# Optimization experiments

Hardware: AMD Instinct MI355X
Metric: run time of the kernel (lower is better)

Reference implementation:

```python
"""Hybrid bidirectional encoder trunk (DEPTH layers) applied to two request groups with shared weights.

Inputs:  x_prompt (BATCH, SEQ, D_MODEL), x_sample (DEC_BATCH, DEC_SEQ, D_MODEL),
         mem_prompt (BATCH, 256, D_MODEL), mem_sample (DEC_BATCH, 256, D_MODEL), plus stacked per-layer weights.
Outputs: (y_prompt (BATCH, SEQ, D_MODEL), y_sample (DEC_BATCH, DEC_SEQ, D_MODEL)).

Per layer:
  h = RMSNorm(x); one combined projection h @ w_in -> [q | k | v | gMLP z | branch gate logits]
  A = GQA(qk-RMSNorm, 2-D axial rotary, bidirectional, swept in 128-query blocks) @ w_attn_o
  S = spatial gating unit (u * (W_s LN(v) + b) over 128-position chunks, 8 channel groups) @ w_sg_o
  x += (sigmoid(g_A) * A + sigmoid(g_S) * S) @ w_out
  x += cross-attention(RMSNorm(x) -> RMSNorm(mem), 4 heads)
  x += FFN: (GELU(dwconv3(h W_a)) * (h W_b)) W_down, h = RMSNorm(x)
Final RMSNorm.
"""
import jax, jax.numpy as jnp
from jax import lax

D_MODEL = 2048
BATCH = 4
SEQ = 2048
DEPTH = 4
DEC_BATCH = 16
DEC_SEQ = 2048

GRID_W = 64
HEAD_DIM = 128
N_HEADS = D_MODEL // HEAD_DIM
N_KV_HEADS = N_HEADS // 4
Q_BLOCK = 128
ROPE_BASE = 10000.0
SG_WIDTH = D_MODEL
SG_GROUPS = 8
SG_CHUNK = 128
N_MEM = 256
X_HEADS = 4
X_HEAD_DIM = D_MODEL // X_HEADS
D_FF = 5632
CONV_W = 3
EPS = 1e-6

Q_COLS = N_HEADS * HEAD_DIM
KV_COLS = N_KV_HEADS * HEAD_DIM
N_IN = Q_COLS + 2 * KV_COLS + 2 * SG_WIDTH + 2 * D_MODEL


def rms_norm(x, g):
    xf = x.astype(jnp.float32)
    y = xf * lax.rsqrt(jnp.mean(xf * xf, axis=-1, keepdims=True) + EPS)
    return (y * g.astype(jnp.float32)).astype(x.dtype)


def layer_norm(x, g, b):
    xf = x.astype(jnp.float32)
    mu = jnp.mean(xf, axis=-1, keepdims=True)
    xc = xf - mu
    y = xc * lax.rsqrt(jnp.mean(xc * xc, axis=-1, keepdims=True) + EPS)
    return (y * g.astype(jnp.float32) + b.astype(jnp.float32)).astype(x.dtype)


def axial_rope_tables(seq_len, dtype):
    rows = seq_len // GRID_W
    t = jnp.arange(rows * GRID_W)
    row = (t // GRID_W).astype(jnp.float32)
    col = (t % GRID_W).astype(jnp.float32)
    quarter = HEAD_DIM // 4
    inv = ROPE_BASE ** (-jnp.arange(quarter, dtype=jnp.float32) / quarter)
    ang_r = row[:, None] * inv[None, :]
    ang_c = col[:, None] * inv[None, :]
    ang = jnp.concatenate([ang_r, ang_r, ang_c, ang_c], axis=-1)
    return jnp.cos(ang).astype(dtype), jnp.sin(ang).astype(dtype)


def apply_rope(x, cos, sin):
    quarter = HEAD_DIM // 4
    x4 = x.reshape(x.shape[:-1] + (2, 2, quarter))
    rot = jnp.stack([-x4[..., 1, :], x4[..., 0, :]], axis=-2).reshape(x.shape)
    return x * cos[None, :, None, :] + rot * sin[None, :, None, :]


def grid_attention(q, k, v):
    B, S = q.shape[0], q.shape[1]
    nb = S // Q_BLOCK
    grp = N_HEADS // N_KV_HEADS
    qb = q.reshape(B, nb, Q_BLOCK, N_KV_HEADS, grp, HEAD_DIM).transpose(1, 0, 2, 3, 4, 5)
    scale = HEAD_DIM ** -0.5

    def block(qi):
        s = jnp.einsum('bqkgd,bskd->bkgqs', qi, k).astype(jnp.float32) * scale
        p = jax.nn.softmax(s, axis=-1).astype(v.dtype)
        return jnp.einsum('bkgqs,bskd->bqkgd', p, v)

    o = lax.map(block, qb)
    return o.transpose(1, 0, 2, 3, 4, 5).reshape(B, S, N_HEADS * HEAD_DIM)


def spatial_gating(z, ln_g, ln_b, w_s, b_s):
    B, S = z.shape[0], z.shape[1]
    u, v = jnp.split(z, 2, axis=-1)
    v = layer_norm(v, ln_g, ln_b)
    nc = S // SG_CHUNK
    cg = SG_WIDTH // SG_GROUPS
    vc = v.reshape(B, nc, SG_CHUNK, SG_GROUPS, cg)
    mixed = jnp.einsum('gpq,bnqgc->bnpgc', w_s, vc) + b_s.T[:, :, None]
    return u * mixed.reshape(B, S, SG_WIDTH)


def memory_attention(h, mem, w_xq, w_xkv, w_xo):
    B, S = h.shape[0], h.shape[1]
    n_mem = mem.shape[1]
    q = (h @ w_xq).reshape(B, S, X_HEADS, X_HEAD_DIM)
    k, v = jnp.split(mem @ w_xkv, 2, axis=-1)
    k = k.reshape(B, n_mem, X_HEADS, X_HEAD_DIM)
    v = v.reshape(B, n_mem, X_HEADS, X_HEAD_DIM)
    s = jnp.einsum('bshd,bnhd->bhsn', q, k).astype(jnp.float32) * (X_HEAD_DIM ** -0.5)
    p = jax.nn.softmax(s, axis=-1).astype(v.dtype)
    o = jnp.einsum('bhsn,bnhd->bshd', p, v).reshape(B, S, D_MODEL)
    return o @ w_xo


def depthwise_conv(a, w, b):
    S = a.shape[1]
    pad = CONV_W // 2
    ap = jnp.pad(a, ((0, 0), (pad, CONV_W - 1 - pad), (0, 0)))
    out = b
    for j in range(CONV_W):
        out = out + ap[:, j:j + S] * w[j]
    return out


def trunk(x, mem, params):
    (norm_mix_g, w_in, q_norm_g, k_norm_g, w_attn_o, sg_norm_g, sg_norm_b,
     w_spatial, b_spatial, w_sg_o, w_out, norm_x_g, norm_mem_g, w_xq, w_xkv,
     w_xo, norm_ffn_g, w_ffn_up, conv_w, conv_b, w_ffn_down, final_norm_g) = params
    B, S = x.shape[0], x.shape[1]
    cos, sin = axial_rope_tables(S, x.dtype)
    splits = [Q_COLS, Q_COLS + KV_COLS, Q_COLS + 2 * KV_COLS, Q_COLS + 2 * KV_COLS + 2 * SG_WIDTH]
    for l in range(DEPTH):
        h = rms_norm(x, norm_mix_g[l])
        q, k, v, z, gates = jnp.split(h @ w_in[l], splits, axis=-1)
        q = apply_rope(rms_norm(q.reshape(B, S, N_HEADS, HEAD_DIM), q_norm_g[l]), cos, sin)
        k = apply_rope(rms_norm(k.reshape(B, S, N_KV_HEADS, HEAD_DIM), k_norm_g[l]), cos, sin)
        v = v.reshape(B, S, N_KV_HEADS, HEAD_DIM)
        branch_a = grid_attention(q, k, v) @ w_attn_o[l]
        branch_s = spatial_gating(jax.nn.gelu(z), sg_norm_g[l], sg_norm_b[l],
                                  w_spatial[l], b_spatial[l]) @ w_sg_o[l]
        g_a, g_s = jnp.split(jax.nn.sigmoid(gates), 2, axis=-1)
        x = x + (g_a * branch_a + g_s * branch_s) @ w_out[l]
        x = x + memory_attention(rms_norm(x, norm_x_g[l]), rms_norm(mem, norm_mem_g[l]),
                                 w_xq[l], w_xkv[l], w_xo[l])
        h = rms_norm(x, norm_ffn_g[l])
        a, b = jnp.split(h @ w_ffn_up[l], 2, axis=-1)
        a = depthwise_conv(a, conv_w[l], conv_b[l])
        x = x + (jax.nn.gelu(a) * b) @ w_ffn_down[l]
    return rms_norm(x, final_norm_g)


def setup_inputs(seed: int = 0) -> dict:
    key = jax.random.key(seed)
    ks = jax.random.split(key, 32)

    def nrm(k, shape, scale):
        return jax.random.normal(k, shape, dtype=jnp.float32) * scale

    def gain(k, shape):
        return 1.0 + nrm(k, shape, 0.02)

    return {
        "x_prompt": nrm(ks[0], (BATCH, SEQ, D_MODEL), 1.0),
        "x_sample": nrm(ks[1], (DEC_BATCH, DEC_SEQ, D_MODEL), 1.0),
        "mem_prompt": nrm(ks[2], (BATCH, N_MEM, D_MODEL), 1.0),
        "mem_sample": nrm(ks[3], (DEC_BATCH, N_MEM, D_MODEL), 1.0),
        "norm_mix_g": gain(ks[4], (DEPTH, D_MODEL)),
        "w_in": nrm(ks[5], (DEPTH, D_MODEL, N_IN), D_MODEL ** -0.5),
        "q_norm_g": gain(ks[6], (DEPTH, HEAD_DIM)),
        "k_norm_g": gain(ks[7], (DEPTH, HEAD_DIM)),
        "w_attn_o": nrm(ks[8], (DEPTH, Q_COLS, D_MODEL), Q_COLS ** -0.5),
        "sg_norm_g": gain(ks[9], (DEPTH, SG_WIDTH)),
        "sg_norm_b": nrm(ks[10], (DEPTH, SG_WIDTH), 0.02),
        "w_spatial": nrm(ks[11], (DEPTH, SG_GROUPS, SG_CHUNK, SG_CHUNK), 0.5 * SG_CHUNK ** -0.5),
        "b_spatial": 1.0 + nrm(ks[12], (DEPTH, SG_GROUPS, SG_CHUNK), 0.02),
        "w_sg_o": nrm(ks[13], (DEPTH, SG_WIDTH, D_MODEL), SG_WIDTH ** -0.5),
        "w_out": nrm(ks[14], (DEPTH, D_MODEL, D_MODEL), D_MODEL ** -0.5),
        "norm_x_g": gain(ks[15], (DEPTH, D_MODEL)),
        "norm_mem_g": gain(ks[16], (DEPTH, D_MODEL)),
        "w_xq": nrm(ks[17], (DEPTH, D_MODEL, D_MODEL), D_MODEL ** -0.5),
        "w_xkv": nrm(ks[18], (DEPTH, D_MODEL, 2 * D_MODEL), D_MODEL ** -0.5),
        "w_xo": nrm(ks[19], (DEPTH, D_MODEL, D_MODEL), D_MODEL ** -0.5),
        "norm_ffn_g": gain(ks[20], (DEPTH, D_MODEL)),
        "w_ffn_up": nrm(ks[21], (DEPTH, D_MODEL, 2 * D_FF), D_MODEL ** -0.5),
        "conv_w": nrm(ks[22], (DEPTH, CONV_W, D_FF), CONV_W ** -0.5),
        "conv_b": nrm(ks[23], (DEPTH, D_FF), 0.02),
        "w_ffn_down": nrm(ks[24], (DEPTH, D_FF, D_MODEL), D_FF ** -0.5),
        "final_norm_g": gain(ks[25], (D_MODEL,)),
    }


def reference(x_prompt, x_sample, mem_prompt, mem_sample, norm_mix_g, w_in, q_norm_g,
              k_norm_g, w_attn_o, sg_norm_g, sg_norm_b, w_spatial, b_spatial, w_sg_o,
              w_out, norm_x_g, norm_mem_g, w_xq, w_xkv, w_xo, norm_ffn_g, w_ffn_up,
              conv_w, conv_b, w_ffn_down, final_norm_g):
    params = (norm_mix_g, w_in, q_norm_g, k_norm_g, w_attn_o, sg_norm_g, sg_norm_b,
              w_spatial, b_spatial, w_sg_o, w_out, norm_x_g, norm_mem_g, w_xq, w_xkv,
              w_xo, norm_ffn_g, w_ffn_up, conv_w, conv_b, w_ffn_down, final_norm_g)
    y_prompt = trunk(x_prompt, mem_prompt, params)
    y_sample = trunk(x_sample, mem_sample, params)
    return (y_prompt, y_sample)
```

## Files before the change

### kernel.hip

```cpp
#include <hip/hip_runtime.h>
#include <hip/hip_bf16.h>
#include <cstdio>
#include <cstdint>

#ifndef ONLY
#define ONLY -1
#endif
#define PH(n) (ONLY < 0 || ONLY == (n))
constexpr int DM = 2048, NB = 20, SEQ = 2048, T = NB * SEQ, DEPTH = 4;
constexpr int NIN = 11264, DFF = 5632, HFF = DFF / 2  , NMEM = 256, MEMROWS = NB * NMEM;
constexpr int C_Q = 0, C_K = 2048, C_V = 2560, C_U = 3072, C_VS = 5120, C_GA = 7168, C_GS = 9216;
constexpr float EPS = 1e-6f;

namespace pg8 {
#define PG8_LAS __attribute__((address_space(3)))
typedef unsigned short bf16_t;
typedef short bf16x8 __attribute__((ext_vector_type(8)));
typedef float f32x4 __attribute__((ext_vector_type(4)));
typedef float f32x2 __attribute__((ext_vector_type(2)));
typedef unsigned u32x4 __attribute__((ext_vector_type(4)));
constexpr int BM = 256, BK = 64, HALF = 128, HTB = HALF * BK * 2, STAGE_BYTES = 8 * HTB, NXCD = 8, WGM = 4;

__host__ __device__ __forceinline__ int lds_byte(int r, int c) { const int st = (r >> 4) * 2 + (c >> 5), rr = r & 15, cc = c & 31, ob = rr * 64 + cc * 2; return st * 1024 + (ob ^ (((ob >> 9) & 1) << 5)); }
__host__ __device__ __forceinline__ void stage_rc(int b, int& R, int& C) { const int st = b / 1024, sb = b % 1024, swz = sb ^ (((sb >> 9) & 1) << 5); R = (st >> 1) * 16 + swz / 64; C = (st & 1) * 32 + (swz % 64) / 2; }
__host__ __device__ __forceinline__ int perm32(int rho) { const int n = rho >> 4, i = rho & 15; return 8 * (i >> 2) + 4 * n + (i & 3); }

struct Unit { int z1, z2, pm, pn; };
struct Gemm { const bf16_t* A; const bf16_t* Bt; int lda, ldb, K; long aS1, aS2, bS1, bS2; long jA = 0, jB = 0; int tj = 0; };
struct Sched {
    int Z2, nM, nN, nwg, G, c, rev;
    __device__ __forceinline__ void init(int Z, int Z2_, int nM_, int nN_, int G_, int c_, int rev_ = 0) { Z2 = Z2_; nM = nM_; nN = nN_; nwg = Z * nM_ * nN_; G = G_; c = c_; rev = rev_; }
    __device__ __forceinline__ bool next(int i, Unit& u) const {
        int nM = this->nM, nN = this->nN, Z2 = this->Z2; asm volatile("" : "+s"(nM), "+s"(nN), "+s"(Z2));
        const long L = (long)i * G + c; if (L >= nwg) return false;
        int wgid = (int)L; { const int q = nwg / NXCD, r = nwg % NXCD, xcd = wgid % NXCD, off = wgid / NXCD; wgid = (xcd < r ? xcd * (q + 1) : r * (q + 1) + (xcd - r) * q) + off; }
        if (rev) wgid = nwg - 1 - wgid;
        const int per = nM * nN, z = wgid / per, rem = wgid - z * per;
        const int nig = WGM * nN, gid = rem / nig, fm = gid * WGM, gsz = (nM - fm) < WGM ? (nM - fm) : WGM, ri = rem - gid * nig;
        u.pm = fm + (ri % gsz); u.pn = ri / gsz; u.z1 = z / Z2; u.z2 = z - u.z1 * Z2; return true;
    }
};
__device__ __forceinline__ const char* a_tile(const Gemm& g, const Unit& u) { return (const char*)(g.A + ((long)u.z1 * g.aS1 + (long)u.z2 * g.aS2 + (long)u.pm * BM * g.lda)); }
__device__ __forceinline__ const char* b_tile(const Gemm& g, const Unit& u) { return (const char*)(g.Bt + ((long)u.z1 * g.bS1 + (long)u.z2 * g.bS2 + (long)u.pn * BM * g.ldb)); }

__device__ __forceinline__ unsigned cvt_pk_bf16(float lo, float hi) { unsigned r; asm volatile("v_cvt_pk_bf16_f32 %0, %1, %2" : "=v"(r) : "v"(lo), "v"(hi)); return r; }
__device__ __forceinline__ float bf_lo(unsigned w) { return __uint_as_float(w << 16); }
__device__ __forceinline__ float bf_hi(unsigned w) { return __uint_as_float(w & 0xffff0000u); }
__device__ __forceinline__ float gelu_t(float x) { const float e = __builtin_amdgcn_exp2f(x * (-2.302208198f - 0.1029432397f * x * x)); return x * __builtin_amdgcn_rcpf(1.0f + e); }
__device__ __forceinline__ float sigm(float x) { return __builtin_amdgcn_rcpf(1.0f + __builtin_amdgcn_exp2f(-1.4426950409f * x)); }
__device__ __forceinline__ f32x2 gelu_t2(f32x2 x) { const f32x2 t = x * x, u = t * (-0.1029432397f) + (-2.302208198f), a = x * u;
    f32x2 e; e.x = __builtin_amdgcn_exp2f(a.x); e.y = __builtin_amdgcn_exp2f(a.y); const f32x2 d = e + 1.0f;
    f32x2 r; r.x = __builtin_amdgcn_rcpf(d.x); r.y = __builtin_amdgcn_rcpf(d.y); return x * r; }
__device__ __forceinline__ f32x2 sigm2(f32x2 x) { const f32x2 a = x * (-1.4426950409f);
    f32x2 e; e.x = __builtin_amdgcn_exp2f(a.x); e.y = __builtin_amdgcn_exp2f(a.y); const f32x2 d = e + 1.0f;
    f32x2 r; r.x = __builtin_amdgcn_rcpf(d.x); r.y = __builtin_amdgcn_rcpf(d.y); return r; }
#define ACT4(v, F) do { const f32x2 _lo = F((f32x2){v[0], v[1]}), _hi = F((f32x2){v[2], v[3]}); v = (f32x4){_lo.x, _lo.y, _hi.x, _hi.y}; } while (0)

__device__ __forceinline__ int lane_id_opq() { int l; asm volatile("v_mbcnt_lo_u32_b32 %0, -1, 0\n\tv_mbcnt_hi_u32_b32 %0, -1, %0" : "=v"(l)); return l; }
__device__ __forceinline__ float shx(float v, int mask, int lane) { return __int_as_float(__builtin_amdgcn_ds_bpermute((lane ^ mask) << 2, __float_as_int(v))); }
typedef f32x4 Acc[2][2][4][2];
#define EPI_ARGS Acc& acc, const Unit& u, int wr, int wc, int fr, int fq, PG8_LAS unsigned char* xl, const float (&pre)[8]

#define PACK8(w, v0, v1) do { w.x = cvt_pk_bf16(v0[0], v0[1]); w.y = cvt_pk_bf16(v0[2], v0[3]); w.z = cvt_pk_bf16(v1[0], v1[1]); w.w = cvt_pk_bf16(v1[2], v1[3]); } while (0)
#define MUL8(v0, v1, g) do { v0[0] *= bf_lo(g.x); v0[1] *= bf_hi(g.x); v0[2] *= bf_lo(g.y); v0[3] *= bf_hi(g.y); v1[0] *= bf_lo(g.z); v1[1] *= bf_hi(g.z); v1[2] *= bf_lo(g.w); v1[3] *= bf_hi(g.w); } while (0)
#define ADD8(v0, v1, g) do { v0[0] += bf_lo(g.x); v0[1] += bf_hi(g.x); v0[2] += bf_lo(g.y); v0[3] += bf_hi(g.y); v1[0] += bf_lo(g.z); v1[1] += bf_hi(g.z); v1[2] += bf_lo(g.w); v1[3] += bf_hi(g.w); } while (0)
#define ROW_RS8(rs, stats, row0) do { f32x4 _a[2][4], _b[2][4]; \
    _Pragma("unroll") for (int ai = 0; ai < 2; ++ai) _Pragma("unroll") for (int m = 0; m < 4; ++m) { const float* _p = (stats) + (size_t)((row0) + ai * HALF + m * 16) * 8; _a[ai][m] = *(const f32x4*)_p; _b[ai][m] = *(const f32x4*)(_p + 4); } \
    _Pragma("unroll") for (int ai = 0; ai < 2; ++ai) _Pragma("unroll") for (int m = 0; m < 4; ++m) \
        rs[ai][m] = 1.0f / sqrtf(((_a[ai][m][0] + _a[ai][m][1]) + (_a[ai][m][2] + _a[ai][m][3]) + (_b[ai][m][0] + _b[ai][m][1]) + (_b[ai][m][2] + _b[ai][m][3])) * (1.0f / 2048.0f) + 1e-6f); } while (0)
__device__ __forceinline__ void gate2(f32x2& a, f32x2& s, float k) { const f32x2 ta = a * k, ts = s * k;
    f32x2 ea, es; ea.x = __builtin_amdgcn_exp2f(ta.x); ea.y = __builtin_amdgcn_exp2f(ta.y); es.x = __builtin_amdgcn_exp2f(ts.x); es.y = __builtin_amdgcn_exp2f(ts.y);
    const f32x2 da = ea + 1.0f, ds = es + 1.0f;
    f32x2 ra, rs; ra.x = __builtin_amdgcn_rcpf(da.x); ra.y = __builtin_amdgcn_rcpf(da.y); rs.x = __builtin_amdgcn_rcpf(ds.x); rs.y = __builtin_amdgcn_rcpf(ds.y);
    a = ds * ra; s = rs; }
#define GATE4(a, s, k) do { f32x2 _al = {a[0], a[1]}, _ah = {a[2], a[3]}, _sl = {s[0], s[1]}, _sh = {s[2], s[3]}; gate2(_al, _sl, k); gate2(_ah, _sh, k); \
    a = (f32x4){_al.x, _al.y, _ah.x, _ah.y}; s = (f32x4){_sl.x, _sl.y, _sh.x, _sh.y}; } while (0)
template <int MODE, bool PRE_ = false> struct EpiBf16 {
    static constexpr bool MID = false, PERM = true, PRE = PRE_;
    bf16_t* C; int ldc; long cS1, cS2; const float* stats;
    float* lnst; int pn0 = 0;
    __device__ __forceinline__ const float* pre_base(const Unit& u) const { return stats + (size_t)u.pm * BM; }
    __device__ __forceinline__ void operator()(EPI_ARGS) const {
        const int pn = u.pn + pn0;
        int act = 0; if (MODE == 1) act = pn < 20 ? 0 : (pn < 28 ? 1 : 2);
        const bool lnrows = (MODE == 1) && pn >= 20 && pn < 28;
        char* ub = (char*)(C + (long)u.z1 * cS1 + (long)u.z2 * cS2 + (long)u.pm * BM * ldc + pn * BM);
        const unsigned lo = (unsigned)((wr * 64 + fr) * ldc + wc * 32 + 8 * fq) * 2u;
        float rs[2][4];
        if (PRE) {
#pragma unroll
            for (int ai = 0; ai < 2; ++ai)
#pragma unroll
                for (int m = 0; m < 4; ++m) rs[ai][m] = pre[ai * 4 + m]; }
        else if (stats) ROW_RS8(rs, stats, u.pm * BM + wr * 64 + fr);
        else {
#pragma unroll
            for (int ai = 0; ai < 2; ++ai)
#pragma unroll
                for (int m = 0; m < 4; ++m) rs[ai][m] = 1.0f; }
        if (MODE == 1 && act == 2) {
            char* g0 = (char*)(C + (long)u.pm * BM * ldc + C_GA + 128 * (pn - 28));
#pragma unroll
            for (int ai = 0; ai < 2; ++ai)
#pragma unroll
                for (int m = 0; m < 4; ++m) { char* rb = g0 + (size_t)(ai * HALF + m * 16) * ldc * 2;
                    f32x4 a0 = acc[ai][0][m][0], a1 = acc[ai][0][m][1], s0 = acc[ai][1][m][0], s1 = acc[ai][1][m][1]; const float kk = rs[ai][m] * (-1.4426950409f);
                    GATE4(a0, s0, kk); GATE4(a1, s1, kk);
                    asm volatile("s_nop 0" : "+v"(s0), "+v"(s1));
                    { u32x4 w; PACK8(w, a0, a1); *(u32x4*)(rb + lo) = w; }
                    { u32x4 w; PACK8(w, s0, s1); *(u32x4*)(rb + lo + (C_GS - C_GA) * 2) = w; } }
            return; }
#pragma unroll
        for (int ai = 0; ai < 2; ++ai)
#pragma unroll
            for (int m = 0; m < 4; ++m) { char* rb = ub + (size_t)(ai * HALF + m * 16) * ldc * 2;
                float s1 = 0.f, s2 = 0.f;
#pragma unroll
                for (int bj = 0; bj < 2; ++bj) { f32x4 v0 = acc[ai][bj][m][0] * rs[ai][m], v1 = acc[ai][bj][m][1] * rs[ai][m];
                    if (act == 1) { ACT4(v0, gelu_t2); ACT4(v1, gelu_t2); }
                    else if (act == 2) { ACT4(v0, sigm2); ACT4(v1, sigm2); }
                    u32x4 w; PACK8(w, v0, v1);
                    *(u32x4*)(rb + lo + bj * 256) = w;
                    if (MODE == 1 && lnrows) { const f32x4 t = v0 + v1, q = v0 * v0 + v1 * v1; s1 += (t[0] + t[1]) + (t[2] + t[3]); s2 += (q[0] + q[1]) + (q[2] + q[3]); } }
                if (MODE == 1 && lnrows) { const int ln = fq * 16 + fr; s1 += shx(s1, 16, ln); s1 += shx(s1, 32, ln); s2 += shx(s2, 16, ln); s2 += shx(s2, 32, ln);
                    if (fq == 0) ((PG8_LAS f32x2*)xl)[(ai * HALF + wr * 64 + m * 16 + fr) * 4 + wc] = (f32x2){s1, s2}; } }
        if (MODE == 1 && lnrows) {
            asm volatile("s_waitcnt lgkmcnt(0)" ::: "memory"); __builtin_amdgcn_s_barrier(); asm volatile("" ::: "memory");
            if (fq == 0) {
#pragma unroll
                for (int ai = 0; ai < 2; ++ai) { const int r = ai * HALF + wr * 64 + wc * 16 + fr; const PG8_LAS f32x2* q = (const PG8_LAS f32x2*)xl + r * 4;
                    const f32x2 a = q[0], b = q[1], c = q[2], d = q[3];
                    *(f32x2*)(lnst + ((size_t)(u.pm * BM + r) * 8 + (pn - 20)) * 2) = (f32x2){(a.x + b.x) + (c.x + d.x), (a.y + b.y) + (c.y + d.y)}; } }
        }
    }
};
struct EpiRes {
    static constexpr bool MID = false, PERM = true, PRE = false;
    bf16_t* XB; int ldc; long cS1; float* stats; int rows_per_z;
    __device__ __forceinline__ void operator()(EPI_ARGS) const {
        char* ub = (char*)(XB + (long)u.z1 * cS1 + (long)u.pm * BM * ldc + u.pn * BM);
        const unsigned lo = (unsigned)((wr * 64 + fr) * ldc + wc * 32 + 8 * fq) * 2u;
        PG8_LAS float* XS = (PG8_LAS float*)xl;
        const int ln = fq * 16 + fr;
        u32x4 xq[2][4][2];
#pragma unroll
        for (int ai = 0; ai < 2; ++ai)
#pragma unroll
            for (int m = 0; m < 4; ++m)
#pragma unroll
                for (int bj = 0; bj < 2; ++bj) xq[ai][m][bj] = *(const u32x4*)(ub + (size_t)(ai * HALF + m * 16) * ldc * 2 + lo + bj * 256);
        asm volatile("" ::: "memory");
#pragma unroll
        for (int ai = 0; ai < 2; ++ai)
#pragma unroll
            for (int m = 0; m < 4; ++m) { float ss = 0.f;
#pragma unroll
                for (int bj = 0; bj < 2; ++bj) { f32x4 v0 = acc[ai][bj][m][0], v1 = acc[ai][bj][m][1];
                    ADD8(v0, v1, xq[ai][m][bj]);
                    u32x4 w; PACK8(w, v0, v1); *(u32x4*)(ub + (size_t)(ai * HALF + m * 16) * ldc * 2 + lo + bj * 256) = w;
                    ss += (v0[0] * v0[0] + v0[1] * v0[1]) + (v0[2] * v0[2] + v0[3] * v0[3]) + (v1[0] * v1[0] + v1[1] * v1[1]) + (v1[2] * v1[2] + v1[3] * v1[3]); }
                ss += shx(ss, 16, ln); ss += shx(ss, 32, ln); if (fq == 0) XS[(ai * HALF + wr * 64 + m * 16 + fr) * 4 + wc] = ss; }
        asm volatile("s_waitcnt lgkmcnt(0)" ::: "memory"); __builtin_amdgcn_s_barrier(); asm volatile("" ::: "memory");
        if (fq == 0) {
#pragma unroll
            for (int ai = 0; ai < 2; ++ai) { const int r = ai * HALF + wr * 64 + wc * 16 + fr; const f32x4 q = *(const PG8_LAS f32x4*)(XS + r * 4);
                stats[((size_t)u.z1 * rows_per_z + u.pm * BM + r) * 8 + u.pn] = (q[0] + q[1]) + (q[2] + q[3]); } }
    }
};
template <bool FIRST> struct EpiMix {
    static constexpr bool MID = false, PERM = true, PRE = false;
    const bf16_t* G; bf16_t* O; int ld;
    __device__ __forceinline__ void operator()(EPI_ARGS) const {
        const long uo = (long)u.pm * BM * ld + u.pn * BM;
        const char* gb = (const char*)(G + uo); char* ob = (char*)(O + uo);
        const unsigned lo = (unsigned)((wr * 64 + fr) * ld + wc * 32 + 8 * fq) * 2u;
#pragma unroll
        for (int ai = 0; ai < 2; ++ai) {
            u32x4 gq[4][2], oq[4][2];
#pragma unroll
            for (int m = 0; m < 4; ++m)
#pragma unroll
                for (int bj = 0; bj < 2; ++bj) { const size_t ro = (size_t)(ai * HALF + m * 16) * ld * 2; gq[m][bj] = *(const u32x4*)(gb + ro + lo + bj * 256); if (!FIRST) oq[m][bj] = *(const u32x4*)(ob + ro + lo + bj * 256); }
            asm volatile("" ::: "memory");
#pragma unroll
            for (int m = 0; m < 4; ++m)
#pragma unroll
                for (int bj = 0; bj < 2; ++bj) { const size_t ro = (size_t)(ai * HALF + m * 16) * ld * 2;
                    f32x4 v0 = acc[ai][bj][m][0], v1 = acc[ai][bj][m][1];
                    MUL8(v0, v1, gq[m][bj]);
                    if (!FIRST) ADD8(v0, v1, oq[m][bj]);
                    u32x4 w; PACK8(w, v0, v1);
                    *(u32x4*)(ob + ro + lo + bj * 256) = w; }
            asm volatile("" ::: "memory"); }
    }
};
struct EpiMixF {
    static constexpr bool MID = true, PERM = true, PRE = false;
    const bf16_t* GA; const bf16_t* GS; bf16_t* O; int ld;
    __device__ __forceinline__ void mid(Acc& acc, const Unit& u, int wr, int wc, int fr, int fq) const {
        const char* ab = (const char*)(GA + ((long)u.pm * BM * ld + u.pn * BM));
        const unsigned lo = (unsigned)((wr * 64 + fr) * ld + wc * 32 + 8 * fq) * 2u;
#pragma unroll
        for (int ai = 0; ai < 2; ++ai) {
            u32x4 aq[4][2];
#pragma unroll
            for (int m = 0; m < 4; ++m)
#pragma unroll
                for (int bj = 0; bj < 2; ++bj) aq[m][bj] = *(const u32x4*)(ab + (size_t)(ai * HALF + m * 16) * ld * 2 + lo + bj * 256);
            asm volatile("" ::: "memory");
#pragma unroll
            for (int m = 0; m < 4; ++m)
#pragma unroll
                for (int bj = 0; bj < 2; ++bj) MUL8(acc[ai][bj][m][0], acc[ai][bj][m][1], aq[m][bj]);
            asm volatile("" ::: "memory"); }
    }
    __device__ __forceinline__ void operator()(EPI_ARGS) const {
        const long uo = (long)u.pm * BM * ld + u.pn * BM;
        const char* gb = (const char*)(GS + uo); char* ob = (char*)(O + uo);
        const unsigned lo = (unsigned)((wr * 64 + fr) * ld + wc * 32 + 8 * fq) * 2u;
#pragma unroll
        for (int ai = 0; ai < 2; ++ai) {
            u32x4 gq[4][2];
#pragma unroll
            for (int m = 0; m < 4; ++m)
#pragma unroll
                for (int bj = 0; bj < 2; ++bj) { const size_t ro = (size_t)(ai * HALF + m * 16) * ld * 2; gq[m][bj] = *(const u32x4*)(gb + ro + lo + bj * 256); }
            asm volatile("" ::: "memory");
#pragma unroll
            for (int m = 0; m < 4; ++m)
#pragma unroll
                for (int bj = 0; bj < 2; ++bj) { const size_t ro = (size_t)(ai * HALF + m * 16) * ld * 2;
                    f32x4 v0 = acc[ai][bj][m][0], v1 = acc[ai][bj][m][1];
                    MUL8(v0, v1, gq[m][bj]);
                    u32x4 w; PACK8(w, v0, v1);
                    *(u32x4*)(ob + ro + lo + bj * 256) = w; }
            asm volatile("" ::: "memory"); }
    }
};
struct EpiSpatial {
    static constexpr bool MID = false, PERM = true, PRE = false;
    bf16_t* U; int ld; const float* bs;
    __device__ __forceinline__ void operator()(EPI_ARGS) const {
        char* ub = (char*)(U + (long)u.z1 * BM * ld + u.z2 * BM);
        const unsigned lo = (unsigned)((wr * 64 + fr) * ld + wc * 32 + 8 * fq) * 2u;
        const float* bp = bs + u.z2 * 128 + wr * 64;
        u32x4 uq[2][4][2]; float bq[4];
#pragma unroll
        for (int m = 0; m < 4; ++m) bq[m] = bp[m * 16 + fr];
#pragma unroll
        for (int ai = 0; ai < 2; ++ai)
#pragma unroll
            for (int m = 0; m < 4; ++m)
#pragma unroll
                for (int bj = 0; bj < 2; ++bj) uq[ai][m][bj] = *(const u32x4*)(ub + (size_t)(ai * HALF + m * 16) * ld * 2 + lo + bj * 256);
        asm volatile("" ::: "memory");
#pragma unroll
        for (int ai = 0; ai < 2; ++ai)
#pragma unroll
            for (int m = 0; m < 4; ++m)
#pragma unroll
                for (int bj = 0; bj < 2; ++bj) {
                    const u32x4 q = uq[ai][m][bj];
                    f32x4 u0 = (f32x4){bf_lo(q.x), bf_hi(q.x), bf_lo(q.y), bf_hi(q.y)}, u1 = (f32x4){bf_lo(q.z), bf_hi(q.z), bf_lo(q.w), bf_hi(q.w)};
                    ACT4(u0, gelu_t2); ACT4(u1, gelu_t2);
                    const f32x4 v0 = (acc[ai][bj][m][0] + bq[m]) * u0, v1 = (acc[ai][bj][m][1] + bq[m]) * u1;
                    u32x4 w; PACK8(w, v0, v1);
                    *(u32x4*)(ub + (size_t)(ai * HALF + m * 16) * ld * 2 + lo + bj * 256) = w; }
    }
};
#define DPP_SHR1 0x111
#define DPP_SHL1 0x101
#define DPP_ROR1 0x121
#define DPP_ROR15 0x12F
#define DPPI(old, src, ctrl) ((unsigned)__builtin_amdgcn_update_dpp((int)(old), (int)(src), ctrl, 0xF, 0xF, false))
struct EpiConv {
    static constexpr bool MID = false, PERM = true, PRE = true;
    __device__ __forceinline__ const float* pre_base(const Unit& u) const { return stats + (size_t)u.pm * BM; }
    const bf16_t* A; bf16_t* O; int ld; const float* stats; const float* cw; const float* cb;
    __device__ __forceinline__ void operator()(EPI_ARGS) const {
        {
#pragma unroll
          for (int ai = 0; ai < 2; ++ai)
#pragma unroll
            for (int m = 0; m < 4; ++m)
#pragma unroll
                for (int bj = 0; bj < 2; ++bj) { acc[ai][bj][m][0] *= pre[ai * 4 + m]; acc[ai][bj][m][1] *= pre[ai * 4 + m]; } }
        const long uo = (long)u.pm * BM * ld + u.pn * BM;
        const char* ab = (const char*)(A + uo); char* ob = (char*)(O + uo);
        const int ld2 = ld * 2;
        const unsigned lo = (unsigned)((wr * 64 + fr) * ld + wc * 32 + 8 * fq) * 2u;
        const unsigned loe = (unsigned)((wr * 64) * ld + wc * 32 + 8 * fq) * 2u;
        const int pm8 = u.pm & 7;
#pragma unroll
        for (int bj = 0; bj < 2; ++bj) {
            const float* pp = cw + u.pn * BM + bj * HALF + wc * 32 + 8 * fq; const float* pb = cb + u.pn * BM + bj * HALF + wc * 32 + 8 * fq;
            const f32x4 w0a = *(const f32x4*)pp, w0b = *(const f32x4*)(pp + 4), w1a = *(const f32x4*)(pp + ld), w1b = *(const f32x4*)(pp + ld + 4),
                        w2a = *(const f32x4*)(pp + 2 * ld), w2b = *(const f32x4*)(pp + 2 * ld + 4), cba = *(const f32x4*)pb, cbb = *(const f32x4*)(pb + 4);
#pragma unroll
            for (int ai = 0; ai < 2; ++ai) {
                const bool tz = (pm8 == 0) && (ai == 0) && (wr == 0), bz = (pm8 == 7) && (ai == 1) && (wr == 1);
                u32x4 qc[4], et, eb;
#pragma unroll
                for (int m = 0; m < 4; ++m) qc[m] = *(const u32x4*)(ab + (size_t)(ai * HALF + m * 16) * ld2 + lo + bj * 256);
                et = *(const u32x4*)(ab + (long)(ai * HALF + (tz ? 0 : -1)) * ld2 + loe + bj * 256);
                eb = *(const u32x4*)(ab + (long)(ai * HALF + (bz ? 63 : 64)) * ld2 + loe + bj * 256);
                asm volatile("" ::: "memory");
                if (tz) et = (u32x4){0u, 0u, 0u, 0u};
                if (bz) eb = (u32x4){0u, 0u, 0u, 0u};
#pragma unroll
                for (int m = 0; m < 4; ++m) {
                    u32x4 zp, zn; const u32x4 zc = qc[m];
#pragma unroll
                    for (int d = 0; d < 4; ++d) {
                        const unsigned X = (m == 0) ? et[d] : DPPI(0, qc[m > 0 ? m - 1 : 0][d], DPP_ROR1);
                        zp[d] = DPPI(X, zc[d], DPP_SHR1);
                        const unsigned Y = (m == 3) ? eb[d] : DPPI(0, qc[m < 3 ? m + 1 : 3][d], DPP_ROR15);
                        zn[d] = DPPI(Y, zc[d], DPP_SHL1); }
#define UNP4(lo4, hi4, QQ) const f32x4 lo4 = (f32x4){bf_lo(QQ.x), bf_hi(QQ.x), bf_lo(QQ.y), bf_hi(QQ.y)}, hi4 = (f32x4){bf_lo(QQ.z), bf_hi(QQ.z), bf_lo(QQ.w), bf_hi(QQ.w)}
                    UNP4(pl, ph, zp); UNP4(cl, ch, zc); UNP4(nl, nh, zn);
#undef UNP4
                    f32x4 c0 = cba + w0a * pl + w1a * cl + w2a * nl, c1 = cbb + w0b * ph + w1b * ch + w2b * nh;
                    ACT4(c0, gelu_t2); ACT4(c1, gelu_t2);
                    const f32x4 v0 = acc[ai][bj][m][0] * c0, v1 = acc[ai][bj][m][1] * c1;
                    u32x4 w; PACK8(w, v0, v1);
                    *(u32x4*)(ob + (size_t)(ai * HALF + m * 16) * ld2 + lo + bj * 256) = w; }
                asm volatile("" ::: "memory"); }
        }
    }
};
struct EpiUp {
    static constexpr bool MID = false, PERM = true, PRE = true;
    bf16_t* O; int ldo; const float* stats; const float* cw; const float* cb; float* EA; float* EB;
    __device__ __forceinline__ const float* pre_base(const Unit& u) const { return stats + (size_t)u.pm * BM; }
    __device__ __forceinline__ void operator()(EPI_ARGS) const {
#pragma unroll
        for (int ai = 0; ai < 2; ++ai)
#pragma unroll
            for (int m = 0; m < 4; ++m)
#pragma unroll
                for (int bj = 0; bj < 2; ++bj) { acc[ai][bj][m][0] *= pre[ai * 4 + m]; acc[ai][bj][m][1] *= pre[ai * 4 + m]; }
        const int ch0 = u.pn * HALF + wc * 32 + 8 * fq;
        const float* pp = cw + ch0; const float* pb = cb + ch0;
        const f32x4 w0a = *(const f32x4*)pp, w0b = *(const f32x4*)(pp + 4), w1a = *(const f32x4*)(pp + ldo), w1b = *(const f32x4*)(pp + ldo + 4),
                    w2a = *(const f32x4*)(pp + 2 * ldo), w2b = *(const f32x4*)(pp + 2 * ldo + 4), cba = *(const f32x4*)pb, cbb = *(const f32x4*)(pb + 4);
        PG8_LAS float* E = (PG8_LAS float*)xl;
        const int cl = wc * 32 + 8 * fq;
#pragma unroll
        for (int ai = 0; ai < 2; ++ai) { const int blk = ai * 2 + wr;
            if (fr == 0)  { *(PG8_LAS f32x4*)(E + (blk * 2 + 0) * HALF + cl) = acc[ai][0][0][0]; *(PG8_LAS f32x4*)(E + (blk * 2 + 0) * HALF + cl + 4) = acc[ai][0][0][1]; }
            if (fr == 15) { *(PG8_LAS f32x4*)(E + (blk * 2 + 1) * HALF + cl) = acc[ai][0][3][0]; *(PG8_LAS f32x4*)(E + (blk * 2 + 1) * HALF + cl + 4) = acc[ai][0][3][1]; } }
        asm volatile("s_waitcnt lgkmcnt(0)" ::: "memory"); __builtin_amdgcn_s_barrier(); asm volatile("" ::: "memory");
        char* ob = (char*)(O + (long)u.pm * BM * ldo + ch0);
        const unsigned lo = (unsigned)((wr * 64 + fr) * ldo) * 2u;
#define DPPF(old, src, ctrl) __uint_as_float((unsigned)__builtin_amdgcn_update_dpp((int)__float_as_uint(old), (int)__float_as_uint(src), ctrl, 0xF, 0xF, false))
#pragma unroll
        for (int ai = 0; ai < 2; ++ai) { const int blk = ai * 2 + wr;
            f32x4 et0 = (f32x4){0.f, 0.f, 0.f, 0.f}, et1 = et0, eb0 = et0, eb1 = et0;
            if (blk > 0) { et0 = *(const PG8_LAS f32x4*)(E + ((blk - 1) * 2 + 1) * HALF + cl); et1 = *(const PG8_LAS f32x4*)(E + ((blk - 1) * 2 + 1) * HALF + cl + 4); }
            if (blk < 3) { eb0 = *(const PG8_LAS f32x4*)(E + ((blk + 1) * 2 + 0) * HALF + cl); eb1 = *(const PG8_LAS f32x4*)(E + ((blk + 1) * 2 + 0) * HALF + cl + 4); }
#pragma unroll
            for (int m = 0; m < 4; ++m) {
                const f32x4 c0 = acc[ai][0][m][0], c1 = acc[ai][0][m][1]; f32x4 p0, p1, n0, n1;
#pragma unroll
                for (int e = 0; e < 4; ++e) {
                    const float X0 = (m == 0) ? et0[e] : DPPF(0.f, acc[ai][0][m > 0 ? m - 1 : 0][0][e], DPP_ROR1), X1 = (m == 0) ? et1[e] : DPPF(0.f, acc[ai][0][m > 0 ? m - 1 : 0][1][e], DPP_ROR1);
                    p0[e] = DPPF(X0, c0[e], DPP_SHR1); p1[e] = DPPF(X1, c1[e], DPP_SHR1);
                    const float Y0 = (m == 3) ? eb0[e] : DPPF(0.f, acc[ai][0][m < 3 ? m + 1 : 3][0][e], DPP_ROR15), Y1 = (m == 3) ? eb1[e] : DPPF(0.f, acc[ai][0][m < 3 ? m + 1 : 3][1][e], DPP_ROR15);
                    n0[e] = DPPF(Y0, c0[e], DPP_SHL1); n1[e] = DPPF(Y1, c1[e], DPP_SHL1); }
                f32x4 g0 = cba + w0a * p0 + w1a * c0 + w2a * n0, g1 = cbb + w0b * p1 + w1b * c1 + w2b * n1;
                ACT4(g0, gelu_t2); ACT4(g1, gelu_t2);
                const f32x4 v0 = acc[ai][1][m][0] * g0, v1 = acc[ai][1][m][1] * g1;
                u32x4 w; PACK8(w, v0, v1);
                *(u32x4*)(ob + (size_t)(ai * HALF + m * 16) * ldo * 2 + lo) = w; } }
#undef DPPF
        if (wr == 0 && fr < 2) { float* ea = EA + ((size_t)u.pm * 4 + fr) * ldo + ch0; *(f32x4*)ea = acc[0][0][0][0]; *(f32x4*)(ea + 4) = acc[0][0][0][1];
            if (fr == 0) { float* eb = EB + ((size_t)u.pm * 2 + 0) * ldo + ch0; *(f32x4*)eb = acc[0][1][0][0]; *(f32x4*)(eb + 4) = acc[0][1][0][1]; } }
        if (wr == 1 && fr >= 14) { float* ea = EA + ((size_t)u.pm * 4 + 2 + (fr - 14)) * ldo + ch0; *(f32x4*)ea = acc[1][0][3][0]; *(f32x4*)(ea + 4) = acc[1][0][3][1];
            if (fr == 15) { float* eb = EB + ((size_t)u.pm * 2 + 1) * ldo + ch0; *(f32x4*)eb = acc[1][1][3][0]; *(f32x4*)(eb + 4) = acc[1][1][3][1]; } }
    }
};
struct EpiSoftmax {
    static constexpr bool MID = false, PERM = true, PRE = false;
    bf16_t* P; int ldc; long cS1; float sc2; const float* stats; int rows_per_z;
    __device__ __forceinline__ void operator()(EPI_ARGS) const {
        PG8_LAS f32x2* X = (PG8_LAS f32x2*)xl;
        float mw[2][4], rsr[2][4]; const int ln = fq * 16 + fr;
        ROW_RS8(rsr, stats, u.z1 * rows_per_z + u.pm * BM + wr * 64 + fr);
#pragma unroll
        for (int ai = 0; ai < 2; ++ai)
#pragma unroll
            for (int m = 0; m < 4; ++m) {
                float mx = -3.0e38f; const float rsc = sc2 * rsr[ai][m];
#pragma unroll
                for (int bj = 0; bj < 2; ++bj)
#pragma unroll
                    for (int n = 0; n < 2; ++n)
#pragma unroll
                        for (int e = 0; e < 4; ++e) { const float v = acc[ai][bj][m][n][e] * rsc; acc[ai][bj][m][n][e] = v; mx = fmaxf(mx, v); }
                mx = fmaxf(mx, shx(mx, 16, ln)); mx = fmaxf(mx, shx(mx, 32, ln));
                float s = 0.f;
#pragma unroll
                for (int bj = 0; bj < 2; ++bj)
#pragma unroll
                    for (int n = 0; n < 2; ++n)
#pragma unroll
                        for (int e = 0; e < 4; ++e) { const float p = __builtin_amdgcn_exp2f(acc[ai][bj][m][n][e] - mx); acc[ai][bj][m][n][e] = p; s += p; }
                s += shx(s, 16, ln); s += shx(s, 32, ln);
                mw[ai][m] = mx;
                if (fq == 0) X[(ai * HALF + wr * 64 + m * 16 + fr) * 4 + wc] = (f32x2){mx, s};
            }
        asm volatile("s_waitcnt lgkmcnt(0)" ::: "memory"); __builtin_amdgcn_s_barrier(); asm volatile("" ::: "memory");
        char* ub = (char*)(P + (long)u.z1 * cS1 + (long)u.pm * BM * ldc + u.pn * BM);
        const unsigned lo = (unsigned)((wr * 64 + fr) * ldc + wc * 32 + 8 * fq) * 2u;
#pragma unroll
        for (int ai = 0; ai < 2; ++ai)
#pragma unroll
            for (int m = 0; m < 4; ++m) { const int r = ai * HALF + wr * 64 + m * 16 + fr;
                const f32x2 a = X[r * 4 + 0], b = X[r * 4 + 1], c = X[r * 4 + 2], d = X[r * 4 + 3];
                const float mt = fmaxf(fmaxf(a.x, b.x), fmaxf(c.x, d.x));
                const float l = a.y * __builtin_amdgcn_exp2f(a.x - mt) + b.y * __builtin_amdgcn_exp2f(b.x - mt) + c.y * __builtin_amdgcn_exp2f(c.x - mt) + d.y * __builtin_amdgcn_exp2f(d.x - mt);
                const float f = __builtin_amdgcn_exp2f(mw[ai][m] - mt) / l;
                char* rb = ub + (size_t)(ai * HALF + m * 16) * ldc * 2;
#pragma unroll
                for (int bj = 0; bj < 2; ++bj) { const f32x4 v0 = acc[ai][bj][m][0] * f, v1 = acc[ai][bj][m][1] * f; u32x4 w; PACK8(w, v0, v1);
                    *(u32x4*)(rb + lo + bj * 256) = w; } }
    }
};

template <class Epi>
__device__ __forceinline__ void gemm_phase(PG8_LAS unsigned char* lds, PG8_LAS unsigned char* xl, const Gemm g, const Sched& S, const Epi& E, const int wid) {
    const int lane = lane_id_opq(), tid = wid * 64 + lane;
    const int wr = wid >> 2, wc = wid & 3, fr = lane & 15, fq = lane >> 4;
    const int K = g.K, nt = K / BK;
    unsigned voffA[2], voffB[2];
#pragma unroll
    for (int i = 0; i < 2; ++i) { int R, C; stage_rc(tid * 16 + i * 8192, R, C); const int Rb = Epi::PERM ? ((R & ~31) + perm32(R & 31)) : R;
        voffA[i] = (unsigned)(R * g.lda + C) * 2u; voffB[i] = (unsigned)(Rb * g.ldb + C) * 2u; }
    const size_t kstep = (size_t)(BK * 2);
    const size_t hstepA = (size_t)HALF * g.lda * 2, hstepB = (size_t)HALF * g.ldb * 2;
    const unsigned ldsw = (unsigned)wid * 1024u;
    const int aoff = lds_byte(wr * 64 + fr, fq * 8), boff = lds_byte(wc * 32 + fr, fq * 8);
#define PG8_SA(b, h) (((b) * 2 + (h)) * HTB)
#define PG8_SB(b, h) ((4 + (b) * 2 + (h)) * HTB)
#define PG8_STAGE(bufoff, gbase, voff) do { _Pragma("unroll") for (int _i = 0; _i < 2; ++_i) \
        __builtin_amdgcn_global_load_lds((const unsigned*)((const char*)(gbase) + (voff)[_i]), (PG8_LAS unsigned*)(lds + (bufoff) + ldsw + _i * 8192), 16, 0, 0); } while (0)
#define PG8_LDA(dst, b, h) do { _Pragma("unroll") for (int m = 0; m < 4; ++m) _Pragma("unroll") for (int k = 0; k < 2; ++k) dst[m][k] = *(const PG8_LAS bf16x8*)(lds + PG8_SA(b, h) + aoff + m * 2048 + k * 1024); } while (0)
#define PG8_LDB(dst, b, h) do { _Pragma("unroll") for (int n = 0; n < 2; ++n) _Pragma("unroll") for (int k = 0; k < 2; ++k) dst[n][k] = *(const PG8_LAS bf16x8*)(lds + PG8_SB(b, h) + boff + n * 2048 + k * 1024); } while (0)
#define PG8_MMA(ai, bj, At, Bt) do { __builtin_amdgcn_s_setprio(1); _Pragma("unroll") for (int m = 0; m < 4; ++m) _Pragma("unroll") for (int n = 0; n < 2; ++n) _Pragma("unroll") for (int k = 0; k < 2; ++k) \
        acc[ai][bj][m][n] = __builtin_amdgcn_mfma_f32_16x16x32_bf16(Bt[n][k], At[m][k], acc[ai][bj][m][n], 0, 0, 0); __builtin_amdgcn_s_setprio(0); } while (0)
#define PG8_WAIT_V(n) asm volatile("s_waitcnt vmcnt(" #n ")" ::: "memory")
#define PG8_WAIT_L(n) asm volatile("s_waitcnt lgkmcnt(" #n ")" ::: "memory")
#define PG8_BAR __builtin_amdgcn_s_barrier()
#define PG8_SCHED __builtin_amdgcn_sched_barrier(0)
    Unit cur, nxt; int ui = 0;
    if (!S.next(0, cur)) return;
    Acc acc;
#pragma unroll
    for (int a = 0; a < 2; ++a)
#pragma unroll
        for (int b = 0; b < 2; ++b)
#pragma unroll
            for (int m = 0; m < 4; ++m)
#pragma unroll
                for (int n = 0; n < 2; ++n) acc[a][b][m][n] = (f32x4){0.f, 0.f, 0.f, 0.f};
    bf16x8 At[4][2], B0[2][2], B1[2][2];
    float prc[8];
#pragma unroll
    for (int k = 0; k < 8; ++k) prc[k] = 1.0f;
    if constexpr (Epi::PRE) { const float* pb = E.pre_base(cur) + wr * 64 + fr;
#pragma unroll
        for (int k = 0; k < 8; ++k) prc[k] = pb[(k >> 2) * HALF + (k & 3) * 16]; }
    const char* cA = a_tile(g, cur); const char* cB = b_tile(g, cur);
    PG8_STAGE(PG8_SB(0, 0), cB, voffB); PG8_STAGE(PG8_SB(0, 1), cB + hstepB, voffB); PG8_STAGE(PG8_SA(0, 0), cA, voffA); PG8_STAGE(PG8_SA(0, 1), cA + hstepA, voffA);
    if (wr == 1) PG8_BAR;
    PG8_WAIT_V(2); PG8_BAR;
    PG8_STAGE(PG8_SB(1, 0), cB + kstep, voffB); PG8_STAGE(PG8_SA(1, 0), cA + kstep, voffA); PG8_STAGE(PG8_SB(1, 1), cB + hstepB + kstep, voffB);
    PG8_WAIT_V(6); PG8_BAR;
    for (;;) {
        const bool has_next = S.next(ui + 1, nxt);
        const char* nA = has_next ? a_tile(g, nxt) : cA; const char* nB = has_next ? b_tile(g, nxt) : cB;
        for (int t = 0; t < nt; t += 2) {
            const bool last = (t == nt - 2);
            long j1 = 0, ja2 = 0, jb2 = 0;
            if constexpr (Epi::MID) {
                if (t == g.tj) { const int lnM = lane_id_opq(); E.mid(acc, cur, wr, wc, lnM & 15, lnM >> 4); }
                if (t >= g.tj) j1 = g.jA;
                if (t + 2 >= g.tj) { ja2 = g.jA; jb2 = g.jB; } }
            const char* a1 = cA + (size_t)(t + 1) * kstep + j1;
            const char* a2 = last ? nA : cA + (size_t)(t + 2) * kstep + ja2; const char* b2 = last ? nB : cB + (size_t)(t + 2) * kstep + jb2;
            const char* a3 = a2 + kstep; const char* b3 = b2 + kstep;
            PG8_LDB(B0, 0, 0); PG8_LDB(B1, 0, 1); PG8_SCHED; PG8_LDA(At, 0, 0); PG8_STAGE(PG8_SA(1, 1), a1 + hstepA, voffA);
            PG8_WAIT_V(8); PG8_WAIT_L(0); PG8_BAR; PG8_MMA(0, 0, At, B0); PG8_MMA(0, 1, At, B1); PG8_BAR; PG8_SCHED;
            PG8_LDA(At, 0, 1); PG8_STAGE(PG8_SB(0, 0), b2, voffB); PG8_STAGE(PG8_SB(0, 1), b2 + hstepB, voffB); PG8_STAGE(PG8_SA(0, 0), a2, voffA);
            PG8_WAIT_V(8); PG8_WAIT_L(0); PG8_BAR; PG8_MMA(1, 0, At, B0); PG8_MMA(1, 1, At, B1); PG8_BAR; PG8_SCHED;
            PG8_LDB(B0, 1, 0); PG8_LDB(B1, 1, 1); PG8_SCHED; PG8_LDA(At, 1, 0); PG8_STAGE(PG8_SA(0, 1), a2 + hstepA, voffA);
            PG8_WAIT_V(8); PG8_WAIT_L(0); PG8_BAR; PG8_MMA(0, 0, At, B0); PG8_MMA(0, 1, At, B1); PG8_BAR; PG8_SCHED;
            PG8_LDA(At, 1, 1); PG8_STAGE(PG8_SB(1, 0), b3, voffB); PG8_STAGE(PG8_SB(1, 1), b3 + hstepB, voffB); PG8_STAGE(PG8_SA(1, 0), a3, voffA);
            PG8_WAIT_V(8); PG8_WAIT_L(0); PG8_BAR; PG8_MMA(1, 0, At, B0); PG8_MMA(1, 1, At, B1); PG8_BAR; PG8_SCHED;
        }
        if (wr == 0) PG8_BAR;
        { const int lnE = lane_id_opq(); const int frE = lnE & 15, fqE = lnE >> 4;
          float prn[8];
#pragma unroll
          for (int k = 0; k < 8; ++k) prn[k] = 1.0f;
          if constexpr (Epi::PRE) { if (has_next) { const float* pb = E.pre_base(nxt) + wr * 64 + frE;
#pragma unroll
              for (int k = 0; k < 8; ++k) prn[k] = pb[(k >> 2) * HALF + (k & 3) * 16]; } }
          E(acc, cur, wr, wc, frE, fqE, xl, prc);
          if constexpr (Epi::PRE) {
#pragma unroll
              for (int k = 0; k < 8; ++k) prc[k] = prn[k]; } }
        if (!has_next) break;
#pragma unroll
        for (int a = 0; a < 2; ++a)
#pragma unroll
            for (int b = 0; b < 2; ++b)
#pragma unroll
                for (int m = 0; m < 4; ++m)
#pragma unroll
                    for (int n = 0; n < 2; ++n) acc[a][b][m][n] = (f32x4){0.f, 0.f, 0.f, 0.f};
        cur = nxt; cA = nA; cB = nB; ++ui;
        if (wr == 1) PG8_BAR;
    }
    PG8_WAIT_V(0);
    PG8_BAR;
#undef PG8_SA
#undef PG8_SB
#undef PG8_STAGE
#undef PG8_LDA
#undef PG8_LDB
#undef PG8_MMA
#undef PG8_WAIT_V
#undef PG8_WAIT_L
#undef PG8_BAR
#undef PG8_SCHED
}
}

namespace attn {
using bf16x8 = __attribute__((ext_vector_type(8))) short;
using s16x4  = __attribute__((ext_vector_type(4))) short;
using f32x16 = __attribute__((ext_vector_type(16))) float;
using u32x4  = __attribute__((ext_vector_type(4))) unsigned;
typedef unsigned short bf16_t;
constexpr int D = 128, NW = 8, QBLK = 32, KVBLK = 64;
constexpr float SCALE = 0.088388347648318440f;
constexpr float THR = 8.f;
constexpr int LD = NIN;
constexpr int NBUF = 3;
constexpr size_t SHM_V = KVBLK * D * 2, SHM_K = KVBLK * D * 2, SHM_WS = NBUF * (SHM_V + SHM_K), SHM_OST = 0;
constexpr int OST_STRIDE = 272, OST_WAVE = 32 * OST_STRIDE;
constexpr size_t SHM_ATTN = SHM_WS + NW * 64 * 4;
static_assert(NW * OST_WAVE <= SHM_WS, "O staging fits inside the ring");
#define KSWZ(row, colB) ((row) * 256 + ((colB) ^ (((row) & 7) << 4)))
#define SBAR() __builtin_amdgcn_sched_barrier(0)
__device__ __forceinline__ int crow(int r, int hi) { return (r & 3) + 8 * (r >> 2) + 4 * hi; }
__device__ __forceinline__ unsigned cvtpk(float lo, float hi) { unsigned r; asm volatile("v_cvt_pk_bf16_f32 %0, %1, %2" : "=v"(r) : "v"(lo), "v"(hi)); return r; }
__device__ __forceinline__ bf16x8 ld8(const bf16_t* p) { return *reinterpret_cast<const bf16x8*>(p); }

__device__ __forceinline__ float fadd_s(float a, float b) { float r; asm("v_add_f32 %0, %1, %2" : "=v"(r) : "v"(a), "v"(b)); return r; }
__device__ __forceinline__ void expHalf(f32x16& p0) {
#pragma unroll
  for (int r = 0; r < 16; ++r) p0[r] = __builtin_amdgcn_exp2f(p0[r]);
}
__device__ __forceinline__ void finishSM(f32x16& p0, f32x16& p1, float& l_reg, bf16x8& pa0, bf16x8& pa1, bf16x8& pa2, bf16x8& pa3) {
#pragma unroll
  for (int r = 0; r < 16; ++r) p1[r] = __builtin_amdgcn_exp2f(p1[r]);
  asm volatile("s_nop 0" : "+v"(p1));
  float s0 = fadd_s(p0[0], p0[1]), s1 = fadd_s(p0[2], p0[3]), s2 = fadd_s(p0[4], p0[5]), s3 = fadd_s(p0[6], p0[7]);
#pragma unroll
  for (int r = 8; r < 16; r += 4) { s0 = fadd_s(s0, p0[r]); s1 = fadd_s(s1, p0[r + 1]); s2 = fadd_s(s2, p0[r + 2]); s3 = fadd_s(s3, p0[r + 3]); }
#pragma unroll
  for (int r = 0; r < 16; r += 4) { s0 = fadd_s(s0, p1[r]); s1 = fadd_s(s1, p1[r + 1]); s2 = fadd_s(s2, p1[r + 2]); s3 = fadd_s(s3, p1[r + 3]); }
  l_reg = fadd_s(l_reg, fadd_s(fadd_s(s0, s1), fadd_s(s2, s3)));
#define PK4(P, BASE, OUT) do { unsigned a0 = cvtpk(P[BASE + 0], P[BASE + 1]), a1 = cvtpk(P[BASE + 2], P[BASE + 3]);   \
    unsigned b0 = cvtpk(P[BASE + 4], P[BASE + 5]), b1 = cvtpk(P[BASE + 6], P[BASE + 7]);                              \
    asm volatile("s_nop 1" : "+v"(a0), "+v"(a1), "+v"(b0), "+v"(b1));     \
    auto r0 = __builtin_amdgcn_permlane32_swap(a0, b0, false, false); auto r1 = __builtin_amdgcn_permlane32_swap(a1, b1, false, false); \
    u32x4 w = {r0[0], r1[0], r0[1], r1[1]}; OUT = *reinterpret_cast<bf16x8*>(&w); } while (0)
  PK4(p0, 0, pa0); PK4(p0, 8, pa1); PK4(p1, 0, pa2); PK4(p1, 8, pa3);
#undef PK4
}
__device__ __forceinline__ void qkt(f32x16& p0, f32x16& p1, const bf16_t* Ks, const bf16x8* qr, int r32, int hi) {
  p0 = f32x16{}; p1 = f32x16{};
#pragma unroll
  for (int d0 = 0; d0 < 8; ++d0) { int cb = (d0 * 16 + hi * 8) * 2;
    bf16x8 b0 = *reinterpret_cast<const bf16x8*>((const char*)Ks + KSWZ(r32, cb));
    bf16x8 b1 = *reinterpret_cast<const bf16x8*>((const char*)Ks + KSWZ(32 + r32, cb));
    p0 = __builtin_amdgcn_mfma_f32_32x32x16_bf16(b0, qr[d0], p0, 0, 0, 0);
    p1 = __builtin_amdgcn_mfma_f32_32x32x16_bf16(b1, qr[d0], p1, 0, 0, 0); }
}
__device__ __forceinline__ int v_st(int k, int c) { const int kk = (k & ~0xC) | ((k & 4) << 1) | ((k & 8) >> 1); return ((kk >> 3) * 4 + (c >> 5)) * 512 + ((kk & 7) * 32 + (c & 31)) * 2; }
__device__ __forceinline__ int v_rd_base(int lane) { return ((lane & 3) << 3) | (((lane >> 2) & 3) << 6) | (((lane >> 4) & 1) << 5) | (((lane >> 5) & 1) << 8); }
constexpr int v_rd_off(int d0, int ks, int half) { return d0 * 512 + ks * 4096 + half * 2048; }
template <int OFF> __device__ __forceinline__ s16x4 tr_read(int vb) {
  s16x4 r; asm volatile("ds_read_b64_tr_b16 %0, %1 offset:%2" : "=&v"(r) : "v"(vb), "i"(OFF) : "memory"); return r;
}
template <int D0> __device__ __forceinline__ void pv_one(f32x16& od, int vb, bf16x8 pa0, bf16x8 pa1, bf16x8 pa2, bf16x8 pa3) {
  const s16x4 l0 = tr_read<v_rd_off(D0, 0, 0)>(vb), h0 = tr_read<v_rd_off(D0, 0, 1)>(vb), l1 = tr_read<v_rd_off(D0, 1, 0)>(vb), h1 = tr_read<v_rd_off(D0, 1, 1)>(vb);
  const s16x4 l2 = tr_read<v_rd_off(D0, 2, 0)>(vb), h2 = tr_read<v_rd_off(D0, 2, 1)>(vb), l3 = tr_read<v_rd_off(D0, 3, 0)>(vb), h3 = tr_read<v_rd_off(D0, 3, 1)>(vb);
  asm volatile("s_waitcnt lgkmcnt(0)" ::: "memory"); SBAR();
#define PK(L, H) (bf16x8){L[0], L[1], L[2], L[3], H[0], H[1], H[2], H[3]}
  od = __builtin_amdgcn_mfma_f32_32x32x16_bf16(pa0, PK(l0, h0), od, 0, 0, 0);
  od = __builtin_amdgcn_mfma_f32_32x32x16_bf16(pa1, PK(l1, h1), od, 0, 0, 0);
  od = __builtin_amdgcn_mfma_f32_32x32x16_bf16(pa2, PK(l2, h2), od, 0, 0, 0);
  od = __builtin_amdgcn_mfma_f32_32x32x16_bf16(pa3, PK(l3, h3), od, 0, 0, 0);
#undef PK
}
__device__ __forceinline__ void pv_d0(f32x16* o, int vb, bf16x8 pa0, bf16x8 pa1, bf16x8 pa2, bf16x8 pa3) {
  pv_one<0>(o[0], vb, pa0, pa1, pa2, pa3); pv_one<1>(o[1], vb, pa0, pa1, pa2, pa3); pv_one<2>(o[2], vb, pa0, pa1, pa2, pa3); pv_one<3>(o[3], vb, pa0, pa1, pa2, pa3);
}
__device__ __forceinline__ void attn_dense_body(const bf16_t* Qb, const bf16_t* __restrict__ Kh, const bf16_t* __restrict__ Vh, bf16_t* Ob, int seq, char* lds, const int wid,
                                                const float* __restrict__ qg, const float* __restrict__ rope, int t0) {
  const int lane = pg8::lane_id_opq(), tid = wid * 64 + lane;
  const int r32 = lane & 31, hi = lane >> 5;
  bf16_t* V_lds = (bf16_t*)lds; bf16_t* K_lds = (bf16_t*)(lds + NBUF * SHM_V);
  float* ws = (float*)(lds + SHM_WS) + wid * 64; float* li_l = ws;
  float l_reg = 0; f32x16 o[4] = {}; bf16x8 qr[8];
  const bf16_t* Qw = Qb + (long)(wid * QBLK + r32) * LD + hi * 8;
#pragma unroll
  for (int d0 = 0; d0 < 8; ++d0) qr[d0] = ld8(Qw + d0 * 16);
  {
    float y[8][8]; float ss = 0.f;
#pragma unroll
    for (int d0 = 0; d0 < 8; ++d0) { const u32x4 w = __builtin_bit_cast(u32x4, qr[d0]);
      y[d0][0] = __uint_as_float(w.x << 16); y[d0][1] = __uint_as_float(w.x & 0xffff0000u); y[d0][2] = __uint_as_float(w.y << 16); y[d0][3] = __uint_as_float(w.y & 0xffff0000u);
      y[d0][4] = __uint_as_float(w.z << 16); y[d0][5] = __uint_as_float(w.z & 0xffff0000u); y[d0][6] = __uint_as_float(w.w << 16); y[d0][7] = __uint_as_float(w.w & 0xffff0000u);
#pragma unroll
      for (int e = 0; e < 8; ++e) ss += y[d0][e] * y[d0][e]; }
    { auto rr = __builtin_amdgcn_permlane32_swap(__float_as_uint(ss), __float_as_uint(ss), false, false); ss = __uint_as_float(rr[0]) + __uint_as_float(rr[1]); }
    const float rs = (SCALE * 1.4426950408889634f) / sqrtf(ss * (1.f / 128.f) + 1e-6f);
#pragma unroll
    for (int d0 = 0; d0 < 8; ++d0) { const float* gp = qg + d0 * 16 + hi * 8;
#pragma unroll
      for (int e = 0; e < 8; ++e) y[d0][e] *= rs * gp[e]; }
    const int t = t0 + wid * QBLK + r32;
#pragma unroll
    for (int a = 0; a < 2; ++a) {
      const float* cp = rope + (size_t)((a ? (t & 63) : (t >> 6)) * 32 + hi * 8) * 2;
#pragma unroll
      for (int h1 = 0; h1 < 2; ++h1) {
        float c[8], sn[8];
#pragma unroll
        for (int e = 0; e < 8; ++e) { c[e] = cp[(h1 * 16 + e) * 2]; sn[e] = cp[(h1 * 16 + e) * 2 + 1]; }
        const int dA = a * 4 + h1, dB = dA + 2;
#pragma unroll
        for (int e = 0; e < 8; ++e) { const float xa = y[dA][e], xb = y[dB][e]; y[dA][e] = xa * c[e] - xb * sn[e]; y[dB][e] = xb * c[e] + xa * sn[e]; }
      } }
#pragma unroll
    for (int d0 = 0; d0 < 8; ++d0) { u32x4 w = {cvtpk(y[d0][0], y[d0][1]), cvtpk(y[d0][2], y[d0][3]), cvtpk(y[d0][4], y[d0][5]), cvtpk(y[d0][6], y[d0][7])}; qr[d0] = __builtin_bit_cast(bf16x8, w); }
  }
  const int sr = tid >> 4, sc = (tid & 15) * 8, vst0 = v_st(sr, sc), vst1 = v_st(32 + sr, sc);
  const int vb0 = (int)(uintptr_t)V_lds + v_rd_base(lane);
  struct { bf16x8 vs0, vs1, ks0, ks1; } sr_[1];
#define SLOAD(i, k0) do { sr_[i].vs0 = ld8(&Vh[(long)((k0) + sr) * LD + sc]); sr_[i].vs1 = ld8(&Vh[(long)((k0) + 32 + sr) * LD + sc]); \
    sr_[i].ks0 = ld8(&Kh[(long)((k0) + sr) * LD + sc]); sr_[i].ks1 = ld8(&Kh[(long)((k0) + 32 + sr) * LD + sc]); } while (0)
#define SWRITE(off, i) do { *(bf16x8*)((char*)V_lds + (off) + vst0) = sr_[i].vs0;          \
    *(bf16x8*)((char*)V_lds + (off) + vst1) = sr_[i].vs1; int kc = sc * 2;               \
    *(bf16x8*)((char*)K_lds + (off) + KSWZ(sr, kc)) = sr_[i].ks0;                       \
    *(bf16x8*)((char*)K_lds + (off) + KSWZ(32 + sr, kc)) = sr_[i].ks1; } while (0)
#define SWAIT() asm volatile("s_waitcnt vmcnt(0)" ::: "memory")
  f32x16 pA0, pA1, pB0, pB1; bf16x8 pa0, pa1, pa2, pa3; const int NT = seq / KVBLK;
  if (wid >= 4) __builtin_amdgcn_s_setprio(1);
  SLOAD(0, 0); SWAIT(); SWRITE(0, 0);
  SLOAD(0, KVBLK); SWAIT(); SWRITE((int)SHM_V, 0); __syncthreads();
  qkt(pA0, pA1, K_lds, qr, r32, hi); expHalf(pA0);
  int o0 = 0, o1 = (int)SHM_V, o2 = 2 * (int)SHM_V;
#define STEP(PC0, PC1, PN0, PN1, jj, DO_QKT, DO_LOAD) do { \
    SBAR(); if (DO_QKT) qkt(PN0, PN1, (bf16_t*)((char*)K_lds + o1), qr, r32, hi); \
    finishSM(PC0, PC1, l_reg, pa0, pa1, pa2, pa3); SBAR(); \
    if (DO_LOAD) SLOAD(0, ((jj) + 2) * KVBLK); SBAR(); \
    pv_d0(o, vb0 + o0, pa0, pa1, pa2, pa3); if (DO_QKT) expHalf(PN0); \
    if (DO_LOAD) { SWAIT(); SWRITE(o2, 0); } \
    __syncthreads(); \
    { const int t_ = o0; o0 = o1; o1 = o2; o2 = t_; } } while (0)
  int j = 0;
  for (; j + 3 < NT; j += 2) { STEP(pA0, pA1, pB0, pB1, j, true, true); STEP(pB0, pB1, pA0, pA1, j + 1, true, true); }
  STEP(pA0, pA1, pB0, pB1, j, true, false);
  STEP(pB0, pB1, pA0, pA1, j + 1, false, false);
#undef STEP
  __builtin_amdgcn_s_setprio(0);
  { auto rr = __builtin_amdgcn_permlane32_swap(__float_as_uint(l_reg), __float_as_uint(l_reg), false, false); l_reg = __uint_as_float(rr[0]) + __uint_as_float(rr[1]); }
  if (hi == 0) li_l[r32] = l_reg; asm volatile("s_waitcnt lgkmcnt(0)" ::: "memory");
  float rli[16];
#pragma unroll
  for (int r = 0; r < 16; ++r) rli[r] = __builtin_amdgcn_rcpf(li_l[crow(r, hi)]);
  char* stg = lds + SHM_OST + wid * OST_WAVE;
#pragma unroll
  for (int r = 0; r < 16; ++r) { const int orow = crow(r, hi);
#pragma unroll
    for (int d0 = 0; d0 < 4; ++d0) { const float v = o[d0][r] * rli[r]; const unsigned w = cvtpk(v, v); *(bf16_t*)(stg + orow * OST_STRIDE + (d0 * 32 + r32) * 2) = (bf16_t)(w & 0xffffu); } }
  asm volatile("s_waitcnt lgkmcnt(0)" ::: "memory");
  bf16_t* Ow = Ob + (long)(wid * QBLK) * LD;
#pragma unroll
  for (int i = 0; i < 8; ++i) { const int c = i * 64 + lane, row = c >> 4, ch = c & 15; const u32x4 v = *(const u32x4*)(stg + row * OST_STRIDE + ch * 16); *(u32x4*)(Ow + (long)row * LD + ch * 8) = v; }
  asm volatile("s_waitcnt lgkmcnt(0)" ::: "memory");
  __syncthreads();
#undef SLOAD
#undef SWRITE
#undef SWAIT
}
#undef KSWZ
#undef SBAR
}

constexpr size_t MiB = 1u << 20;
constexpr size_t WS_CTL = 0, CTL_ZERO_BYTES = 1 * MiB;
constexpr size_t WS_ROPE = 1 * MiB;
constexpr size_t WS_STATS = 2 * MiB;
constexpr size_t WS_W = 4 * MiB;
constexpr size_t W_IN_T = WS_W;
constexpr size_t W_AO_T = W_IN_T + (size_t)NIN * DM * 2;
constexpr size_t W_SO_T = W_AO_T + (size_t)DM * DM * 2;
constexpr size_t W_OUT_T = W_SO_T + (size_t)DM * DM * 2;
constexpr size_t W_XQ_B = W_OUT_T + (size_t)DM * DM * 2;
constexpr size_t W_XKV_T = W_XQ_B + (size_t)DM * DM * 2;
constexpr size_t W_XO_T = W_XKV_T + (size_t)2 * DM * DM * 2;
constexpr size_t W_UP_T = W_XO_T + (size_t)DM * DM * 2;
constexpr size_t W_DN_T = W_UP_T + (size_t)2 * DFF * DM * 2;
constexpr size_t W_SBLK = W_DN_T + (size_t)DM * DFF * 2;
constexpr size_t WS_WEND = W_SBLK + (size_t)8 * 256 * 256 * 2;
constexpr size_t WS_H = 172 * MiB;
constexpr size_t WS_MEMN = WS_H + (size_t)T * DM * 2;
constexpr size_t WS_KV = WS_MEMN + (size_t)MEMROWS * DM * 2;
constexpr size_t WS_QKT = WS_KV + (size_t)MEMROWS * 2 * DM * 2;
constexpr size_t WS_VWT = WS_QKT + (size_t)NB * 1024 * DM * 2;
constexpr size_t WS_P = WS_VWT + (size_t)NB * 1024 * DM * 2;
constexpr size_t WS_BIG = WS_P + (size_t)T * 1024 * 2;
constexpr size_t WS_END = WS_BIG + (size_t)T * NIN * 2;
static_assert(WS_WEND <= WS_H, "weights fit below H");
constexpr int CW_BAR = 4096;

constexpr int RING_OFF = 0, RING_BYTES = 131072;
constexpr int XCH_OFF = 131072;
constexpr int MISC_OFF = 139264;
constexpr int LDS_BYTES = 147456;
static_assert(attn::SHM_ATTN <= MISC_OFF, "attention LDS fits");

#define GAS __attribute__((address_space(1)))
#define LAS __attribute__((address_space(3)))
typedef unsigned short bf16;
typedef unsigned v4u __attribute__((ext_vector_type(4)));
typedef float f32x4 __attribute__((ext_vector_type(4)));
typedef float f32x2 __attribute__((ext_vector_type(2)));
typedef GAS unsigned gu32;
#define RLX_AGENT __ATOMIC_RELAXED, __HIP_MEMORY_SCOPE_AGENT
#define LDS_WAIT() asm volatile("s_waitcnt lgkmcnt(0)" ::: "memory")
#define VM_WAIT() asm volatile("s_waitcnt vmcnt(0)" ::: "memory")
__device__ __forceinline__ unsigned f2bf(float f) { unsigned u = __builtin_bit_cast(unsigned, f); return (u + 0x7fffu + ((u >> 16) & 1u)) >> 16; }
__device__ __forceinline__ unsigned pk2(float lo, float hi) { return f2bf(lo) | (f2bf(hi) << 16); }
__device__ __forceinline__ float blo(unsigned w) { return __uint_as_float(w << 16); }
__device__ __forceinline__ float bhi(unsigned w) { return __uint_as_float(w & 0xffff0000u); }

#define XB_TMO      128
#define XB_XCNT(j)  (256  + 64 * (j))
#define XB_XSUB(j)  (1280 + 64 * (j))
#define XB_XGEN(j)  (2304 + 64 * (j))
#define XB_TOP      3328
#define XB_TOPGEN   3392
#define XCD_BAR_WORDS 3456
#define XB_SPIN_CAP (1u << 18)
__device__ __forceinline__ unsigned xb_ld(unsigned* p)              { return __hip_atomic_load(p, __ATOMIC_RELAXED, __HIP_MEMORY_SCOPE_AGENT); }
__device__ __forceinline__ unsigned xb_add(unsigned* p, unsigned v) { return __hip_atomic_fetch_add(p, v, __ATOMIC_RELAXED, __HIP_MEMORY_SCOPE_AGENT); }
__device__ __forceinline__ unsigned xb_xcc_id() { return (unsigned)__builtin_amdgcn_s_getreg((3 << 11) | 20) & 0xFu; }
#define XB_SPIN(cond, bar) do { unsigned _sp = 0; while (cond) { __builtin_amdgcn_s_sleep(1); \
    if ((++_sp & 255u) == 0u) { if (xb_ld(&(bar)[XB_TMO])) break; if (_sp > XB_SPIN_CAP) { atomicAdd(&(bar)[XB_TMO], 1u); break; } } } } while (0)
struct XcdBarrier { unsigned* bar; unsigned x; volatile LAS unsigned* st; };
__device__ __forceinline__ XcdBarrier xcd_barrier_post(unsigned* bar, volatile LAS unsigned* st) {
    XcdBarrier b; b.bar = bar; b.x = xb_xcc_id(); b.st = st;
    if (threadIdx.x == 0) (void)xb_add(&bar[XB_XCNT(b.x)], 1u);
    return b;
}
__device__ __forceinline__ void xcd_barrier_complete(unsigned* bar, unsigned x, unsigned& nloc, unsigned& nx) {
    const unsigned G = gridDim.x * gridDim.y * gridDim.z;
    unsigned sum, cnt, mine, sp = 0u;
    for (;;) {
        sum = 0u; cnt = 0u; mine = 0u;
#pragma unroll
        for (unsigned j = 0; j < 16; ++j) { const unsigned c = xb_ld(&bar[XB_XCNT(j)]); sum += c; cnt += (c > 0u) ? 1u : 0u; mine = (j == x) ? c : mine; }
        if (sum == G) break;
        __builtin_amdgcn_s_sleep(1);
        if ((++sp & 255u) == 0u) { if (xb_ld(&bar[XB_TMO])) break; if (sp > XB_SPIN_CAP) { atomicAdd(&bar[XB_TMO], 1u); break; } }
    }
    nloc = mine > 0u ? mine : 1u; nx = cnt > 0u ? cnt : 1u;
}
__device__ __forceinline__ void xcd_barrier(const XcdBarrier& b, const int wave) {
    asm volatile("s_waitcnt vmcnt(0)" ::: "memory");
    __syncthreads();
    if (wave == 0 && pg8::lane_id_opq() == 0) {
        unsigned* bar = b.bar;
        __builtin_amdgcn_s_waitcnt(0);
        unsigned nloc = b.st[0], nx = b.st[1];
        if (nloc == 0u) { xcd_barrier_complete(bar, b.x, nloc, nx); b.st[0] = nloc; b.st[1] = nx; }
        const unsigned old = xb_add(&bar[XB_XSUB(b.x)], 1u);
        const unsigned gen = old / nloc;
        if (old + 1u == (gen + 1u) * nloc) {
            __builtin_amdgcn_fence(__ATOMIC_RELEASE, "agent");
            asm volatile("s_waitcnt vmcnt(0)" ::: "memory");
            const unsigned og = xb_add(&bar[XB_TOP], 1u);
            const unsigned tg = og / nx;
            if (og + 1u == (tg + 1u) * nx) xb_add(&bar[XB_TOPGEN], 1u);
            else XB_SPIN(xb_ld(&bar[XB_TOPGEN]) == tg, bar);
            __builtin_amdgcn_fence(__ATOMIC_ACQUIRE, "agent");
            xb_add(&bar[XB_XGEN(b.x)], 1u);
            asm volatile("s_waitcnt vmcnt(0)" ::: "memory");
        } else {
            XB_SPIN(xb_ld(&bar[XB_XGEN(b.x)]) == gen, bar);
            __builtin_amdgcn_fence(__ATOMIC_ACQUIRE, "agent");
            asm volatile("s_waitcnt vmcnt(0)" ::: "memory");
        }
    }
    __syncthreads();
}

__device__ __forceinline__ int opq(int v) { asm volatile("" : "+v"(v)); return v; }
__device__ __forceinline__ float wave_sum(float v, int lane) {
#pragma unroll
    for (int o = 1; o < 64; o <<= 1) v += pg8::shx(v, o, lane);
    return v;
}
__device__ __forceinline__ void transpose_item(const float* W, int N, bf16* WT, int ldt, int k0, int n0, long drow0, LAS float* scr, int lane, const float* gain = nullptr) {
    float wv[32];
#pragma unroll
    for (int i = 0; i < 32; ++i) { const int kk = 2 * i + (lane >> 5); wv[i] = __builtin_nontemporal_load(&W[(size_t)(k0 + kk) * N + n0 + (lane & 31)]); }
#pragma unroll
    for (int i = 0; i < 32; ++i) { const int kk = 2 * i + (lane >> 5); float w = wv[i]; if (gain) w *= gain[k0 + kk]; scr[kk * 33 + (lane & 31)] = w; }
    LDS_WAIT(); asm volatile("" ::: "memory");
    const int c = lane & 7;
#pragma unroll
    for (int j = 0; j < 4; ++j) { const int n = (lane >> 3) + 8 * j; const LAS float* s = scr + (8 * c) * 33 + n;
        v4u o; o.x = pk2(s[0 * 33], s[1 * 33]); o.y = pk2(s[2 * 33], s[3 * 33]); o.z = pk2(s[4 * 33], s[5 * 33]); o.w = pk2(s[6 * 33], s[7 * 33]);
        *(GAS v4u*)(WT + (size_t)(drow0 + n) * ldt + k0 + 8 * c) = o; }
    LDS_WAIT(); asm volatile("" ::: "memory");
}
__device__ __forceinline__ void rms_row_to_bf16(const float* xrow, const float* gain, bf16* orow, float* xcopy, int lane) {
    const GAS f32x4* xr = (const GAS f32x4*)xrow + lane;
    f32x4 v[8]; float s = 0.f;
#pragma unroll
    for (int j = 0; j < 8; ++j) { v[j] = xr[64 * j]; s += (v[j].x * v[j].x + v[j].y * v[j].y) + (v[j].z * v[j].z + v[j].w * v[j].w); }
    if (xcopy) { GAS f32x4* xc = (GAS f32x4*)xcopy + lane;
#pragma unroll
        for (int j = 0; j < 8; ++j) xc[64 * j] = v[j]; }
    const float rs = 1.0f / sqrtf(wave_sum(s, lane) * (1.f / DM) + EPS);
    const GAS f32x4* gr = (const GAS f32x4*)gain + lane;
    GAS unsigned long long* o8 = (GAS unsigned long long*)orow + lane;
#pragma unroll
    for (int j = 0; j < 8; ++j) { const f32x4 g = gr[64 * j];
        o8[64 * j] = (unsigned long long)pk2(v[j].x * rs * g.x, v[j].y * rs * g.y) | ((unsigned long long)pk2(v[j].z * rs * g.z, v[j].w * rs * g.w) << 32); }
}

__device__ __forceinline__ void x_row_init2(const float* xrow, bf16* orow, float* st, float* rsf, int lane) {
    f32x4 v[2][8];
#pragma unroll
    for (int r = 0; r < 2; ++r)
#pragma unroll
        for (int j = 0; j < 8; ++j) v[r][j] = ((const GAS f32x4*)(xrow + (size_t)r * DM) + lane)[64 * j];
#pragma unroll
    for (int r = 0; r < 2; ++r) {
        GAS unsigned long long* o8 = (GAS unsigned long long*)(orow + (size_t)r * DM) + lane;
        float s = 0.f;
#pragma unroll
        for (int j = 0; j < 8; ++j) { const f32x4 w = v[r][j]; s += (w.x * w.x + w.y * w.y) + (w.z * w.z + w.w * w.w);
            o8[64 * j] = (unsigned long long)pk2(w.x, w.y) | ((unsigned long long)pk2(w.z, w.w) << 32); }
        s = wave_sum(s, lane);
        if (lane < 8) st[r * 8 + lane] = lane == 0 ? s : 0.f;
        if (lane == 0) rsf[r] = 1.0f / sqrtf(s * (1.f / DM) + EPS);
    }
}

struct Args { const float* in[26]; float* out; unsigned char* ws; };
static_assert(sizeof(Args) == 28 * 8, "no padding in Args");

__global__ void __launch_bounds__(512, 2) fwd_kernel(Args args) {
    extern __shared__ __attribute__((aligned(16))) unsigned char lds[];
    LAS unsigned char* L = (LAS unsigned char*)lds;
    volatile LAS unsigned* MISC = (volatile LAS unsigned*)(L + MISC_OFF);
    const int tid = threadIdx.x, wave = __builtin_amdgcn_readfirstlane(tid >> 6);
#define lane0 (pg8::lane_id_opq())
    const int G = gridDim.x, bx = blockIdx.x;
    const int vcu = (G % 8 == 0) ? (bx % 8) * (G / 8) + bx / 8 : bx;
    const int gw = vcu * 8 + wave, NGW = G * 8;
    for (int u = tid; u < 64; u += 512) ((LAS unsigned*)(L + MISC_OFF))[u] = 0u;
    __syncthreads();
    XcdBarrier bar = xcd_barrier_post((unsigned*)(args.ws + WS_CTL) + CW_BAR, MISC + 8);
#define GRID_BAR() xcd_barrier(bar, wave)
    LAS unsigned char* const RING = L + RING_OFF;
    LAS unsigned char* const XCH = L + XCH_OFF;
typedef const Args __attribute__((address_space(4))) CArgs;
constexpr int I_IN = (DM / 64) * (NIN / 32), I_SQ = (DM / 64) * (DM / 32), I_KV = (DM / 64) * (2 * DM / 32), I_UP = (DM / 64) * (2 * DFF / 32), I_DN = (DFF / 64) * (DM / 32);
constexpr int NITEMS = I_IN + 4 * I_SQ + I_KV + I_UP + I_DN, I_EARLY7 = I_IN, I_EARLYU = I_IN + 4 * I_SQ + I_KV;
#define CONV_ITEMS(LL, IT_LO, IT_HI, W0, NW) do { \
    const float* w_in = ka->in[5] + (size_t)(LL) * DM * NIN; const float* w_ao = ka->in[8] + (size_t)(LL) * DM * DM; const float* w_so = ka->in[13] + (size_t)(LL) * DM * DM; \
    const float* w_out = ka->in[14] + (size_t)(LL) * DM * DM; const float* w_xkv = ka->in[18] + (size_t)(LL) * DM * 2 * DM; const float* w_xo = ka->in[19] + (size_t)(LL) * DM * DM; \
    const float* w_up = ka->in[21] + (size_t)(LL) * DM * 2 * DFF; const float* w_dn = ka->in[24] + (size_t)(LL) * DFF * DM; const float* gmix = ka->in[4] + (size_t)(LL) * DM; const float* gffn = ka->in[20] + (size_t)(LL) * DM; \
    for (int it = (IT_LO) + (W0); it < (IT_HI); it += (NW)) { \
                int r = it; \
                if (r < I_IN) { const int nb = NIN / 32; const int n0 = 32 * (r % nb); long d0 = n0; \
                    if (n0 >= C_GA) { const int iss = n0 >= C_GS, ch = n0 - (iss ? C_GS : C_GA); d0 = C_GA + (long)(ch / 128) * 256 + iss * 128 + (ch % 128); } \
                    transpose_item(w_in, NIN, (bf16*)(ws + W_IN_T), DM, 64 * (r / nb), n0, d0, scr, lane, gmix); continue; } r -= I_IN; \
                if (r < I_SQ) { const int nb = DM / 32; transpose_item(w_ao, DM, (bf16*)(ws + W_AO_T), DM, 64 * (r / nb), 32 * (r % nb), 32 * (r % nb), scr, lane); continue; } r -= I_SQ; \
                if (r < I_SQ) { const int nb = DM / 32; transpose_item(w_so, DM, (bf16*)(ws + W_SO_T), DM, 64 * (r / nb), 32 * (r % nb), 32 * (r % nb), scr, lane); continue; } r -= I_SQ; \
                if (r < I_SQ) { const int nb = DM / 32; transpose_item(w_out, DM, (bf16*)(ws + W_OUT_T), DM, 64 * (r / nb), 32 * (r % nb), 32 * (r % nb), scr, lane); continue; } r -= I_SQ; \
                if (r < I_SQ) { const int nb = DM / 32; transpose_item(w_xo, DM, (bf16*)(ws + W_XO_T), DM, 64 * (r / nb), 32 * (r % nb), 32 * (r % nb), scr, lane); continue; } r -= I_SQ; \
                if (r < I_KV) { const int nb = 2 * DM / 32; transpose_item(w_xkv, 2 * DM, (bf16*)(ws + W_XKV_T), DM, 64 * (r / nb), 32 * (r % nb), 32 * (r % nb), scr, lane); continue; } r -= I_KV; \
                if (r < I_UP) { const int nb = 2 * DFF / 32; const int n0 = 32 * (r % nb); const int isb = n0 >= DFF, ch = n0 - isb * DFF; \
                    transpose_item(w_up, 2 * DFF, (bf16*)(ws + W_UP_T), DM, 64 * (r / nb), n0, (long)(ch / 128) * 256 + isb * 128 + (ch % 128), scr, lane, gffn); continue; } r -= I_UP; \
                { const int nb = DM / 32; transpose_item(w_dn, DM, (bf16*)(ws + W_DN_T), DFF, 64 * (r / nb), 32 * (r % nb), 32 * (r % nb), scr, lane); } \
            } \
    } while (0)
#define PHASE_ENV \
    CArgs* ka = (CArgs*)__builtin_amdgcn_kernarg_segment_ptr(); asm volatile("" : "+s"(ka)); \
    int G_o = (int)gridDim.x; asm volatile("" : "+s"(G_o)); const int G = G_o, NGW = G_o * 8; (void)G; (void)NGW; \
    unsigned char* const ws = ka->ws; float* const X = ka->out; \
    bf16* const Hb = (bf16*)(ws + WS_H); bf16* const MEMN = (bf16*)(ws + WS_MEMN); bf16* const KV = (bf16*)(ws + WS_KV); bf16* const QKT = (bf16*)(ws + WS_QKT); \
    bf16* const VWT = (bf16*)(ws + WS_VWT); bf16* const Pb = (bf16*)(ws + WS_P); bf16* const BIG = (bf16*)(ws + WS_BIG); f32x2* const ROPE = (f32x2*)(ws + WS_ROPE); \
    float* const STATS = (float*)(ws + WS_STATS); float* const RSF0 = (float*)(ws + WS_STATS + 3 * MiB / 2); float* const RSF2 = RSF0 + T; bf16* const VLT = (bf16*)ka->out; float* const LNST = (float*)((char*)ka->out + (size_t)200 * MiB);   \
    (void)X; (void)Hb; (void)MEMN; (void)KV; (void)QKT; (void)VWT; (void)Pb; (void)BIG; (void)ROPE; (void)STATS; (void)RSF0; (void)RSF2; (void)VLT; (void)LNST

    for (int l = 0; l < DEPTH; ++l) {
#if PH(0)
        { PHASE_ENV;
        {
            const int lane = opq(lane0);
            LAS float* scr = (LAS float*)(RING + wave * 16384);
            const float* w_in = ka->in[5] + (size_t)l * DM * NIN;
            const float* w_ao = ka->in[8] + (size_t)l * DM * DM;
            const float* w_so = ka->in[13] + (size_t)l * DM * DM;
            const float* w_out = ka->in[14] + (size_t)l * DM * DM;
            const float* w_xq = ka->in[17] + (size_t)l * DM * DM;
            const float* w_xkv = ka->in[18] + (size_t)l * DM * 2 * DM;
            const float* w_xo = ka->in[19] + (size_t)l * DM * DM;
            const float* w_up = ka->in[21] + (size_t)l * DM * 2 * DFF;
            const float* w_dn = ka->in[24] + (size_t)l * DFF * DM;
            const float* gmix = ka->in[4] + (size_t)l * DM; const float* gffn = ka->in[20] + (size_t)l * DM; const float* gxn = ka->in[15] + (size_t)l * DM;
            { const int b7 = (NB * 8 * 4) % G, bu = ((T / 256) * (2 * DFF / 256)) % G;
              const int lo = l == 0 ? 0 : (bu > 0 ? I_EARLYU : (b7 > 0 ? I_EARLY7 : 0));
              CONV_ITEMS(l, lo, NITEMS, gw, NGW); }
            { const size_t n8 = (size_t)DM * DM / 8; bf16* dst = (bf16*)(ws + W_XQ_B);
              for (size_t i = (size_t)gw * 64 + lane; i < n8; i += (size_t)NGW * 64) { const float gd = gxn[i >> 8]; const f32x4 a = *(const f32x4*)(w_xq + i * 8) * gd, b = *(const f32x4*)(w_xq + i * 8 + 4) * gd;
                  v4u o; o.x = pk2(a.x, a.y); o.y = pk2(a.z, a.w); o.z = pk2(b.x, b.y); o.w = pk2(b.z, b.w); *(v4u*)(dst + i * 8) = o; } }
            { const float* wsp = ka->in[11] + (size_t)l * 8 * 128 * 128; bf16* dst = (bf16*)(ws + W_SBLK); const size_t n8 = (size_t)8 * 256 * 256 / 8;
              for (size_t i = (size_t)gw * 64 + lane; i < n8; i += (size_t)NGW * 64) { const int e = (int)(i * 8), g = e >> 16, pp = (e >> 8) & 255, qq = e & 255;
                  v4u o = (v4u){0u, 0u, 0u, 0u};
                  if ((pp >> 7) == (qq >> 7)) { const float* s = wsp + ((size_t)g * 128 + (pp & 127)) * 128 + (qq & 127); const f32x4 a = *(const f32x4*)s, b = *(const f32x4*)(s + 4);
                      o.x = pk2(a.x, a.y); o.y = pk2(a.z, a.w); o.z = pk2(b.x, b.y); o.w = pk2(b.z, b.w); }
                  *(v4u*)(dst + i * 8) = o; } }
            if (l == 0) for (int m = gw * 2; m < T; m += NGW * 2) {
                const float* src = m < 4 * SEQ ? ka->in[0] + (size_t)m * DM : ka->in[1] + (size_t)(m - 4 * SEQ) * DM;
                x_row_init2(src, Hb + (size_t)m * DM, STATS + (size_t)m * 8, RSF0 + m, lane);
            }
            else for (int i = gw * 64 + lane; i < T; i += NGW * 64) {
                const f32x4 a = *(const f32x4*)(STATS + (size_t)i * 8), b = *(const f32x4*)(STATS + (size_t)i * 8 + 4);
                RSF0[i] = 1.0f / sqrtf(((a[0] + a[1]) + (a[2] + a[3]) + (b[0] + b[1]) + (b[2] + b[3])) * (1.f / DM) + EPS); }
            const float* gmem = ka->in[16] + (size_t)l * DM;
            for (int m = gw; m < MEMROWS; m += NGW) {
                const float* src = m < 4 * NMEM ? ka->in[2] + (size_t)m * DM : ka->in[3] + (size_t)(m - 4 * NMEM) * DM;
                rms_row_to_bf16(src, gmem, MEMN + (size_t)m * DM, nullptr, lane);
            }
            if (l == 0 && bx == 0 && wave == 0 && lane < 32) {
                double inv = 1.0; for (int j = 0; j < lane; ++j) inv *= 0.74989420933245582;
                const double t2 = inv * inv; double c1 = 1.0, s1 = inv, tc = 1.0, tsn = inv;
                for (int k = 1; k < 14; ++k) { tc *= -t2 / (double)((2 * k - 1) * (2 * k)); c1 += tc; tsn *= -t2 / (double)((2 * k) * (2 * k + 1)); s1 += tsn; }
                double c = 1.0, s = 0.0;
                for (int pos = 0; pos < 64; ++pos) { ROPE[pos * 32 + lane] = (f32x2){(float)c, (float)s}; const double cn = c * c1 - s * s1, sn = s * c1 + c * s1; c = cn; s = sn; }
            }
        }
        }
#endif
        GRID_BAR();
#if PH(1)
        { PHASE_ENV;
        {
            pg8::Gemm g{MEMN, (const bf16*)(ws + W_XKV_T), DM, DM, DM, 0, 0, 0, 0}; pg8::Sched S; S.init(1, 1, MEMROWS / 256, 2 * DM / 256, G, G - 1 - bx);
            pg8::EpiBf16<0> E{KV, 2 * DM, 0, 0, nullptr, nullptr};
            pg8::gemm_phase(RING, XCH, g, S, E, wave);
        }
        {
            pg8::Gemm g{Hb, (const bf16*)(ws + W_IN_T), DM, DM, DM, 0, 0, 0, 0}; pg8::Sched S; S.init(1, 1, T / 256, 28, G, bx, 1);
            pg8::EpiBf16<1, true> E{BIG, NIN, 0, 0, RSF0, LNST};
            pg8::gemm_phase(RING, XCH, g, S, E, wave);
        }
        }
#endif
        GRID_BAR();
#if PH(2)
        { PHASE_ENV;
        {
            const int lane = opq(lane0);
            const float* qg = ka->in[6] + (size_t)l * 128; const float* kg = ka->in[7] + (size_t)l * 128;
            const int hh = lane >> 4, li = lane & 15;
            const int a_ = li >> 3, p_ = (li >> 2) & 1, j0 = (li & 3) * 8;
            for (int row0 = gw * 4; row0 < T; row0 += NGW * 4) {
                bf16* p0 = BIG + (size_t)row0 * NIN + C_K + hh * 128 + li * 8;
                v4u wq[4];
#pragma unroll
                for (int rr = 0; rr < 4; ++rr) wq[rr] = *(const v4u*)(p0 + (size_t)rr * NIN);
#pragma unroll
                for (int rr = 0; rr < 4; ++rr) {
                    const int t = (row0 + rr) & (SEQ - 1), pos = a_ ? (t & 63) : (t >> 6);
                    const v4u w = wq[rr];
                    float y[8] = {blo(w.x), bhi(w.x), blo(w.y), bhi(w.y), blo(w.z), bhi(w.z), blo(w.w), bhi(w.w)};
                    float s = 0.f;
#pragma unroll
                    for (int e = 0; e < 8; ++e) s += y[e] * y[e];
                    s += pg8::shx(s, 1, lane); s += pg8::shx(s, 2, lane); s += pg8::shx(s, 4, lane); s += pg8::shx(s, 8, lane);
                    const float rs = 1.0f / sqrtf(s * (1.f / 128.f) + EPS);
                    const float* gv = kg + li * 8;
                    float o[8];
#pragma unroll
                    for (int e = 0; e < 8; ++e) y[e] = y[e] * rs * gv[e];
#pragma unroll
                    for (int e = 0; e < 8; ++e) { const float yp = pg8::shx(y[e], 4, lane); const f32x2 cs = ROPE[pos * 32 + j0 + e]; o[e] = y[e] * cs.x + (p_ ? yp : -yp) * cs.y; }
                    v4u ow; ow.x = pk2(o[0], o[1]); ow.y = pk2(o[2], o[3]); ow.z = pk2(o[4], o[5]); ow.w = pk2(o[6], o[7]);
                    *(v4u*)(p0 + (size_t)rr * NIN) = ow;
                }
            }
            const float* lng = ka->in[9] + (size_t)l * DM; const float* lnb = ka->in[10] + (size_t)l * DM;
            for (int it = vcu; it < (T / 64) * 2; it += G) {
                const int blk = it >> 1, half = it & 1, t0 = blk * 64 + wave * 8;
                float my_mu = 0.f, my_rs = 0.f;
                {
                    const int r = lane & 7;
                    const float* q = LNST + (size_t)(t0 + r) * 16;
                    const f32x4 a = *(const f32x4*)q, b = *(const f32x4*)(q + 4), c = *(const f32x4*)(q + 8), d = *(const f32x4*)(q + 12);
                    const float s = ((a[0] + a[2]) + (b[0] + b[2])) + ((c[0] + c[2]) + (d[0] + d[2])), s2 = ((a[1] + a[3]) + (b[1] + b[3])) + ((c[1] + c[3]) + (d[1] + d[3]));
                    const float mu = s * (1.f / DM); float var = s2 * (1.f / DM) - mu * mu; var = var < 0.f ? 0.f : var;
                    my_mu = mu; my_rs = 1.0f / sqrtf(var + EPS);
                }
                const int z1 = t0 >> 8, tt = t0 & 255;
#pragma unroll
                for (int q = 0; q < 2; ++q) {
                    const int c0 = half * 1024 + q * 512 + lane * 8;
                    float gch[8], bch[8];
#pragma unroll
                    for (int e = 0; e < 8; ++e) { gch[e] = lng[c0 + e]; bch[e] = lnb[c0 + e]; }
                    unsigned ow[8][4];
                    v4u wr8[8];
#pragma unroll
                    for (int r = 0; r < 8; ++r) wr8[r] = *(const v4u*)(BIG + (size_t)(t0 + r) * NIN + C_VS + c0);
#pragma unroll
                    for (int rp2 = 0; rp2 < 4; ++rp2) {
                        const v4u wa = wr8[2 * rp2], wb = wr8[2 * rp2 + 1];
                        const float mua = __int_as_float(__builtin_amdgcn_readlane(__float_as_int(my_mu), 2 * rp2)), rsa = __int_as_float(__builtin_amdgcn_readlane(__float_as_int(my_rs), 2 * rp2)), mub = __int_as_float(__builtin_amdgcn_readlane(__float_as_int(my_mu), 2 * rp2 + 1)), rsb = __int_as_float(__builtin_amdgcn_readlane(__float_as_int(my_rs), 2 * rp2 + 1));
                        const float fa[8] = {blo(wa.x), bhi(wa.x), blo(wa.y), bhi(wa.y), blo(wa.z), bhi(wa.z), blo(wa.w), bhi(wa.w)};
                        const float fb[8] = {blo(wb.x), bhi(wb.x), blo(wb.y), bhi(wb.y), blo(wb.z), bhi(wb.z), blo(wb.w), bhi(wb.w)};
#pragma unroll
                        for (int e = 0; e < 8; ++e) ow[e][rp2] = pg8::cvt_pk_bf16((fa[e] - mua) * rsa * gch[e] + bch[e], (fb[e] - mub) * rsb * gch[e] + bch[e]);
                    }
#pragma unroll
                    for (int e = 0; e < 8; ++e) { v4u o; o.x = ow[e][0]; o.y = ow[e][1]; o.z = ow[e][2]; o.w = ow[e][3];
                        *(LAS v4u*)(RING + (q * 512 + lane * 8 + e) * 128 + ((wave ^ (lane & 7)) << 4)) = o; }
                }
                __syncthreads();
                {
                    const int p8 = lane & 7, chl = lane >> 3;
                    bf16* dst = VLT + ((size_t)(blk >> 2) * DM + half * 1024 + wave * 128 + chl) * 256 + (blk & 3) * 64 + p8 * 8;
                    v4u rr[16];
#pragma unroll
                    for (int i = 0; i < 16; ++i) { const int ch = wave * 128 + i * 8 + chl; rr[i] = *(const LAS v4u*)(RING + ch * 128 + ((p8 ^ ((ch >> 3) & 7)) << 4)); }
#pragma unroll
                    for (int i = 0; i < 16; ++i) *(v4u*)(dst + (size_t)i * 8 * 256) = rr[i];
                }
                __syncthreads();
            }
        }
        {
            pg8::Gemm g{KV, (const bf16*)(ws + W_XQ_B), 2 * DM, DM, 512, (long)NMEM * 2 * DM, 512, 0, 512}; pg8::Sched S; S.init(NB * 4, 4, 1, 8, G, bx);
            pg8::EpiBf16<0> E{QKT, DM, (long)1024 * DM, (long)256 * DM, nullptr, nullptr};
            pg8::gemm_phase(RING, XCH, g, S, E, wave);
        }
        {
            pg8::Gemm g{(const bf16*)(ws + W_XO_T), KV + DM, DM, 2 * DM, 512, 0, 512, (long)NMEM * 2 * DM, 512}; pg8::Sched S; S.init(NB * 4, 4, 8, 1, G, G - 1 - bx);
            pg8::EpiBf16<0> E{VWT, 1024, (long)DM * 1024, 256, nullptr, nullptr};
            pg8::gemm_phase(RING, XCH, g, S, E, wave);
        }
        }
#endif
        GRID_BAR();
#if PH(3)
        { PHASE_ENV;
        {
            for (int i = 0; ; ++i) {
                const int U = i * G + vcu; if (U >= NB * 128) break;
                const int qb = U & 7, hq = ((U >> 5) & 3) * 4 + ((U >> 3) & 3), kvh = (U >> 5) & 3, b = U >> 7;
                const bf16* Qb = BIG + (size_t)(b * SEQ + qb * 256) * NIN + C_Q + hq * 128;
                const bf16* Kh = BIG + (size_t)(b * SEQ) * NIN + C_K + kvh * 128;
                const bf16* Vh = BIG + (size_t)(b * SEQ) * NIN + C_V + kvh * 128;
                attn::attn_dense_body(Qb, Kh, Vh, (bf16*)Qb, SEQ, (char*)lds, wave, ka->in[6] + (size_t)l * 128, (const float*)ROPE, qb * 256);
            }
        }
        {
            pg8::Gemm g{(const bf16*)(ws + W_SBLK), VLT, 256, 256, 256, 0, (long)256 * 256, (long)DM * 256, (long)256 * 256}; pg8::Sched S; S.init(T / 256 * 8, 8, 1, 1, G, bx);
            pg8::EpiSpatial E{BIG + C_U, NIN, ka->in[12] + (size_t)l * 8 * 128};
            pg8::gemm_phase(RING, XCH, g, S, E, wave);
        }
        {
            pg8::Gemm g{Hb, (const bf16*)(ws + W_IN_T) + (size_t)28 * 256 * DM, DM, DM, DM, 0, 0, 0, 0}; pg8::Sched S; S.init(1, 1, T / 256, 16, G, bx);
            pg8::EpiBf16<1, true> E{BIG, NIN, 0, 0, RSF0, LNST, 28};
            pg8::gemm_phase(RING, XCH, g, S, E, wave);
        }
        }
#endif
        GRID_BAR();
#if PH(4)
        { PHASE_ENV;
        {
            pg8::Gemm g{BIG + C_Q, (const bf16*)(ws + W_AO_T), NIN, DM, 2 * DM, 0, 0, 0, 0, (long)(C_U - C_Q - DM) * 2, (long)W_SO_T - (long)W_AO_T - (long)DM * 2, DM / 64};
            pg8::Sched S; S.init(1, 1, T / 256, DM / 256, G, bx, 1);
            pg8::EpiMixF E{BIG + C_GA, BIG + C_GS, BIG + C_VS, NIN};
            pg8::gemm_phase(RING, XCH, g, S, E, wave);
        }
        }
#endif
        GRID_BAR();
#if PH(5)
        { PHASE_ENV;
        {
            pg8::Gemm g{BIG + C_VS, (const bf16*)(ws + W_OUT_T), NIN, DM, DM, 0, 0, 0, 0}; pg8::Sched S; S.init(1, 1, T / 256, DM / 256, G, bx);
            pg8::EpiRes E{Hb, DM, 0, STATS, 0};
            pg8::gemm_phase(RING, XCH, g, S, E, wave);
        }
        }
#endif
        GRID_BAR();
#if PH(7)
        { PHASE_ENV;
        {
            pg8::Gemm g{Hb, QKT, DM, DM, DM, (long)SEQ * DM, 0, (long)1024 * DM, 0}; pg8::Sched S; S.init(NB, 1, 8, 4, G, bx, 1);
            pg8::EpiSoftmax E{Pb, 1024, (long)SEQ * 1024, 0.044194173824159216f * 1.4426950408889634f, STATS, SEQ};
            pg8::gemm_phase(RING, XCH, g, S, E, wave);
        }
        { const int b7 = (NB * 8 * 4) % G;
          if (l + 1 < DEPTH && b7 > 0 && bx >= b7) { const int lane = opq(lane0); LAS float* scr = (LAS float*)(RING + wave * 16384);
              CONV_ITEMS(l + 1, 0, I_EARLY7, (bx - b7) * 8 + wave, (G - b7) * 8); } }
        }
#endif
        GRID_BAR();
#if PH(8)
        { PHASE_ENV;
        {
            pg8::Gemm g{Pb, VWT, 1024, 1024, 1024, (long)SEQ * 1024, 0, (long)DM * 1024, 0}; pg8::Sched S; S.init(NB, 1, 8, 8, G, bx);
            pg8::EpiRes E{Hb, DM, (long)SEQ * DM, STATS, SEQ};
            pg8::gemm_phase(RING, XCH, g, S, E, wave);
        }
        }
#endif
        GRID_BAR();
#if PH(10)
        { PHASE_ENV; const int lane = opq(lane0);
          for (int i = gw * 64 + lane; i < T; i += NGW * 64) { const f32x4 a = *(const f32x4*)(STATS + (size_t)i * 8), b = *(const f32x4*)(STATS + (size_t)i * 8 + 4);
              RSF2[i] = 1.0f / sqrtf(((a[0] + a[1]) + (a[2] + a[3]) + (b[0] + b[1]) + (b[2] + b[3])) * (1.f / DM) + EPS); } }
        GRID_BAR();
#define FFN_ENV PHASE_ENV; bf16* const ACT = BIG + (size_t)T * DFF;   float* const EA = (float*)BIG;   float* const EB = EA + (size_t)(T / 256) * 4 * DFF;   (void)ACT; (void)EA; (void)EB
        { FFN_ENV;
            pg8::Gemm g{Hb, (const bf16*)(ws + W_UP_T), DM, DM, DM, 0, 0, 0, 0}; pg8::Sched S; S.init(1, 1, T / 256, 2 * DFF / 256, G, bx, 1);
            pg8::EpiUp E{ACT, DFF, RSF2, ka->in[22] + (size_t)l * 3 * DFF, ka->in[23] + (size_t)l * DFF, EA, EB};
            pg8::gemm_phase(RING, XCH, g, S, E, wave);
            { const int bu = ((T / 256) * (2 * DFF / 256)) % G, b7 = (NB * 8 * 4) % G;
              if (l + 1 < DEPTH && bu > 0 && bx >= bu) { const int lane = opq(lane0); LAS float* scr = (LAS float*)(RING + wave * 16384);
                  CONV_ITEMS(l + 1, b7 > 0 ? I_EARLY7 : 0, I_EARLYU, (bx - bu) * 8 + wave, (G - bu) * 8); } }
        }
        GRID_BAR();
        { FFN_ENV; const int lane = opq(lane0);
            const float* cw = ka->in[22] + (size_t)l * 3 * DFF; const float* cb = ka->in[23] + (size_t)l * DFF;
            constexpr int NC8 = DFF / 8, NIT = (T / 256) * 2 * NC8;
            for (int it = gw * 64 + lane; it < NIT; it += NGW * 64) {
                const int c8 = it % NC8, tw = it / NC8, pm = tw >> 1, bot = tw & 1, c0 = c8 * 8;
                const float* ac = EA + ((size_t)pm * 4 + (bot ? 3 : 0)) * DFF + c0;
                const float* ap = bot ? EA + ((size_t)pm * 4 + 2) * DFF + c0 : EA + ((size_t)(pm - 1) * 4 + 3) * DFF + c0;
                const float* an = bot ? EA + ((size_t)(pm + 1) * 4 + 0) * DFF + c0 : EA + ((size_t)pm * 4 + 1) * DFF + c0;
                const bool pz = !bot && (pm & 7) == 0, nz = bot && (pm & 7) == 7;
                const float* bp = EB + ((size_t)pm * 2 + bot) * DFF + c0;
                float o[8];
#pragma unroll
                for (int h = 0; h < 2; ++h) {
                    const f32x4 z = (f32x4){0.f, 0.f, 0.f, 0.f};
                    const f32x4 vc = *(const f32x4*)(ac + 4 * h), vp = pz ? z : *(const f32x4*)((pz ? ac : ap) + 4 * h), vn = nz ? z : *(const f32x4*)((nz ? ac : an) + 4 * h), vb = *(const f32x4*)(bp + 4 * h);
                    const f32x4 w0 = *(const f32x4*)(cw + c0 + 4 * h), w1 = *(const f32x4*)(cw + DFF + c0 + 4 * h), w2 = *(const f32x4*)(cw + 2 * DFF + c0 + 4 * h), bb = *(const f32x4*)(cb + c0 + 4 * h);
#pragma unroll
                    for (int e = 0; e < 4; ++e) o[4 * h + e] = pg8::gelu_t(bb[e] + w0[e] * vp[e] + w1[e] * vc[e] + w2[e] * vn[e]) * vb[e]; }
                v4u ow; ow.x = pk2(o[0], o[1]); ow.y = pk2(o[2], o[3]); ow.z = pk2(o[4], o[5]); ow.w = pk2(o[6], o[7]);
                *(v4u*)(ACT + (size_t)(pm * 256 + (bot ? 255 : 0)) * DFF + c0) = ow;
            }
        }
        GRID_BAR();
        { FFN_ENV;
            pg8::Gemm g{ACT, (const bf16*)(ws + W_DN_T), DFF, DFF, DFF, 0, 0, 0, 0}; pg8::Sched S; S.init(1, 1, T / 256, DM / 256, G, bx);
            pg8::EpiRes E{Hb, DM, 0, STATS, 0};
            pg8::gemm_phase(RING, XCH, g, S, E, wave);
        }
        GRID_BAR();
#endif
    }
    { PHASE_ENV;
        const int lane = opq(lane0);
        const float* gfin = ka->in[25];
        for (int m0 = T - 4 - gw * 4; m0 >= 0; m0 -= NGW * 4) {
            v4u wq[4][4];
#pragma unroll
            for (int r = 0; r < 4; ++r)
#pragma unroll
                for (int j = 0; j < 4; ++j) wq[r][j] = ((const v4u*)(Hb + (size_t)(m0 + r) * DM) + lane)[64 * j];
#pragma unroll
            for (int r = 0; r < 4; ++r) {
                float v[4][8]; float s = 0.f;
#pragma unroll
                for (int j = 0; j < 4; ++j) { const v4u w = wq[r][j]; v[j][0] = blo(w.x); v[j][1] = bhi(w.x); v[j][2] = blo(w.y); v[j][3] = bhi(w.y); v[j][4] = blo(w.z); v[j][5] = bhi(w.z); v[j][6] = blo(w.w); v[j][7] = bhi(w.w);
#pragma unroll
                    for (int e = 0; e < 8; ++e) s += v[j][e] * v[j][e]; }
                const float rs = 1.0f / sqrtf(wave_sum(s, lane) * (1.f / DM) + EPS);
#pragma unroll
                for (int j = 0; j < 4; ++j) { const float* gp = gfin + j * 512 + lane * 8; float* op = X + (size_t)(m0 + r) * DM + j * 512 + lane * 8;
                    const f32x4 g0 = *(const f32x4*)gp, g1 = *(const f32x4*)(gp + 4);
                    *(f32x4*)op = (f32x4){v[j][0] * rs * g0.x, v[j][1] * rs * g0.y, v[j][2] * rs * g0.z, v[j][3] * rs * g0.w};
                    *(f32x4*)(op + 4) = (f32x4){v[j][4] * rs * g1.x, v[j][5] * rs * g1.y, v[j][6] * rs * g1.z, v[j][7] * rs * g1.w}; }
            }
        }
    }
}

extern "C" void kernel_launch(void* const* d_in, const int* in_sizes, int n_in, void* d_out, int out_size, void* d_ws, size_t ws_size, hipStream_t stream) {
    static int grid = 0;
    if (grid == 0) {
        if (n_in != 26 || out_size != T * DM || ws_size < WS_END) { fprintf(stderr, "kernel_launch: shape/workspace mismatch: n_in %d out %d ws %zu (need %zu)\n", n_in, out_size, ws_size, (size_t)WS_END); grid = -1; return; }
        int dev = 0, cus = 0, per_cu = 0;
        if (hipGetDevice(&dev) != hipSuccess || hipDeviceGetAttribute(&cus, hipDeviceAttributeMultiprocessorCount, dev) != hipSuccess) { grid = -1; return; }
        if (hipFuncSetAttribute((const void*)fwd_kernel, hipFuncAttributeMaxDynamicSharedMemorySize, LDS_BYTES) != hipSuccess) { fprintf(stderr, "kernel_launch: hipFuncSetAttribute failed\n"); grid = -1; return; }
        if (hipOccupancyMaxActiveBlocksPerMultiprocessor(&per_cu, (const void*)fwd_kernel, 512, LDS_BYTES) != hipSuccess || per_cu < 1) { fprintf(stderr, "kernel_launch: occupancy query says %d\n", per_cu); }
        (void)hipGetLastError();
        grid = cus;
    }
    if (grid < 0) return;
    (void)hipMemsetAsync((char*)d_ws + WS_CTL, 0, CTL_ZERO_BYTES, stream);
    Args a{};
    for (int i = 0; i < 26; ++i) a.in[i] = (const float*)d_in[i];
    a.out = (float*)d_out; a.ws = (unsigned char*)d_ws;
    hipLaunchKernelGGL(fwd_kernel, dim3(grid), dim3(512), LDS_BYTES, stream, a);
    const hipError_t le = hipPeekAtLastError();
    if (le != hipSuccess) fprintf(stderr, "kernel_launch: launch failed: %s\n", hipGetErrorName(le));
}
```

Before: 24.87 ms.

## Permute A-tile row staging so each lane owns four consecutive output rows

The A-operand staging offsets are permuted so that within each 64-row block, MFMA fragment m of lane fr maps to row 4*fr+m rather than m*16+fr. Every epilogue (stores, stats, softmax, gating, row norms) is re-indexed to match. The depthwise-conv epilogue can then take its neighbouring rows directly from adjacent accumulator registers instead of doing cross-lane DPP rotations, and edge-row exports are simplified. The change aims to cut DPP shuffles and improve store locality, at the cost of a less regular global load pattern for A and a fragile, pervasive indexing change.

```diff
diff --git a/kernel.hip b/kernel.hip
--- a/kernel.hip
+++ b/kernel.hip
@@ -65,7 +65,7 @@
 #define MUL8(v0, v1, g) do { v0[0] *= bf_lo(g.x); v0[1] *= bf_hi(g.x); v0[2] *= bf_lo(g.y); v0[3] *= bf_hi(g.y); v1[0] *= bf_lo(g.z); v1[1] *= bf_hi(g.z); v1[2] *= bf_lo(g.w); v1[3] *= bf_hi(g.w); } while (0)
 #define ADD8(v0, v1, g) do { v0[0] += bf_lo(g.x); v0[1] += bf_hi(g.x); v0[2] += bf_lo(g.y); v0[3] += bf_hi(g.y); v1[0] += bf_lo(g.z); v1[1] += bf_hi(g.z); v1[2] += bf_lo(g.w); v1[3] += bf_hi(g.w); } while (0)
 #define ROW_RS8(rs, stats, row0) do { f32x4 _a[2][4], _b[2][4]; \
-    _Pragma("unroll") for (int ai = 0; ai < 2; ++ai) _Pragma("unroll") for (int m = 0; m < 4; ++m) { const float* _p = (stats) + (size_t)((row0) + ai * HALF + m * 16) * 8; _a[ai][m] = *(const f32x4*)_p; _b[ai][m] = *(const f32x4*)(_p + 4); } \
+    _Pragma("unroll") for (int ai = 0; ai < 2; ++ai) _Pragma("unroll") for (int m = 0; m < 4; ++m) { const float* _p = (stats) + (size_t)((row0) + ai * HALF + m) * 8; _a[ai][m] = *(const f32x4*)_p; _b[ai][m] = *(const f32x4*)(_p + 4); } \
     _Pragma("unroll") for (int ai = 0; ai < 2; ++ai) _Pragma("unroll") for (int m = 0; m < 4; ++m) \
         rs[ai][m] = 1.0f / sqrtf(((_a[ai][m][0] + _a[ai][m][1]) + (_a[ai][m][2] + _a[ai][m][3]) + (_b[ai][m][0] + _b[ai][m][1]) + (_b[ai][m][2] + _b[ai][m][3])) * (1.0f / 2048.0f) + 1e-6f); } while (0)
 __device__ __forceinline__ void gate2(f32x2& a, f32x2& s, float k) { const f32x2 ta = a * k, ts = s * k;
@@ -85,14 +85,14 @@
         int act = 0; if (MODE == 1) act = pn < 20 ? 0 : (pn < 28 ? 1 : 2);
         const bool lnrows = (MODE == 1) && pn >= 20 && pn < 28;
         char* ub = (char*)(C + (long)u.z1 * cS1 + (long)u.z2 * cS2 + (long)u.pm * BM * ldc + pn * BM);
-        const unsigned lo = (unsigned)((wr * 64 + fr) * ldc + wc * 32 + 8 * fq) * 2u;
+        const unsigned lo = (unsigned)((wr * 64 + 4 * fr) * ldc + wc * 32 + 8 * fq) * 2u;
         float rs[2][4];
         if (PRE) {
 #pragma unroll
             for (int ai = 0; ai < 2; ++ai)
 #pragma unroll
                 for (int m = 0; m < 4; ++m) rs[ai][m] = pre[ai * 4 + m]; }
-        else if (stats) ROW_RS8(rs, stats, u.pm * BM + wr * 64 + fr);
+        else if (stats) ROW_RS8(rs, stats, u.pm * BM + wr * 64 + 4 * fr);
         else {
 #pragma unroll
             for (int ai = 0; ai < 2; ++ai)
@@ -103,7 +103,7 @@
 #pragma unroll
             for (int ai = 0; ai < 2; ++ai)
 #pragma unroll
-                for (int m = 0; m < 4; ++m) { char* rb = g0 + (size_t)(ai * HALF + m * 16) * ldc * 2;
+                for (int m = 0; m < 4; ++m) { char* rb = g0 + (size_t)(ai * HALF + m) * ldc * 2;
                     f32x4 a0 = acc[ai][0][m][0], a1 = acc[ai][0][m][1], s0 = acc[ai][1][m][0], s1 = acc[ai][1][m][1]; const float kk = rs[ai][m] * (-1.4426950409f);
                     GATE4(a0, s0, kk); GATE4(a1, s1, kk);
                     asm volatile("s_nop 0" : "+v"(s0), "+v"(s1));
@@ -113,7 +113,7 @@
 #pragma unroll
         for (int ai = 0; ai < 2; ++ai)
 #pragma unroll
-            for (int m = 0; m < 4; ++m) { char* rb = ub + (size_t)(ai * HALF + m * 16) * ldc * 2;
+            for (int m = 0; m < 4; ++m) { char* rb = ub + (size_t)(ai * HALF + m) * ldc * 2;
                 float s1 = 0.f, s2 = 0.f;
 #pragma unroll
                 for (int bj = 0; bj < 2; ++bj) { f32x4 v0 = acc[ai][bj][m][0] * rs[ai][m], v1 = acc[ai][bj][m][1] * rs[ai][m];
@@ -123,7 +123,7 @@
                     *(u32x4*)(rb + lo + bj * 256) = w;
                     if (MODE == 1 && lnrows) { const f32x4 t = v0 + v1, q = v0 * v0 + v1 * v1; s1 += (t[0] + t[1]) + (t[2] + t[3]); s2 += (q[0] + q[1]) + (q[2] + q[3]); } }
                 if (MODE == 1 && lnrows) { const int ln = fq * 16 + fr; s1 += shx(s1, 16, ln); s1 += shx(s1, 32, ln); s2 += shx(s2, 16, ln); s2 += shx(s2, 32, ln);
-                    if (fq == 0) ((PG8_LAS f32x2*)xl)[(ai * HALF + wr * 64 + m * 16 + fr) * 4 + wc] = (f32x2){s1, s2}; } }
+                    if (fq == 0) ((PG8_LAS f32x2*)xl)[(ai * HALF + wr * 64 + 4 * fr + m) * 4 + wc] = (f32x2){s1, s2}; } }
         if (MODE == 1 && lnrows) {
             asm volatile("s_waitcnt lgkmcnt(0)" ::: "memory"); __builtin_amdgcn_s_barrier(); asm volatile("" ::: "memory");
             if (fq == 0) {
@@ -139,7 +139,7 @@
     bf16_t* XB; int ldc; long cS1; float* stats; int rows_per_z;
     __device__ __forceinline__ void operator()(EPI_ARGS) const {
         char* ub = (char*)(XB + (long)u.z1 * cS1 + (long)u.pm * BM * ldc + u.pn * BM);
-        const unsigned lo = (unsigned)((wr * 64 + fr) * ldc + wc * 32 + 8 * fq) * 2u;
+        const unsigned lo = (unsigned)((wr * 64 + 4 * fr) * ldc + wc * 32 + 8 * fq) * 2u;
         PG8_LAS float* XS = (PG8_LAS float*)xl;
         const int ln = fq * 16 + fr;
         u32x4 xq[2][4][2];
@@ -148,7 +148,7 @@
 #pragma unroll
             for (int m = 0; m < 4; ++m)
 #pragma unroll
-                for (int bj = 0; bj < 2; ++bj) xq[ai][m][bj] = *(const u32x4*)(ub + (size_t)(ai * HALF + m * 16) * ldc * 2 + lo + bj * 256);
+                for (int bj = 0; bj < 2; ++bj) xq[ai][m][bj] = *(const u32x4*)(ub + (size_t)(ai * HALF + m) * ldc * 2 + lo + bj * 256);
         asm volatile("" ::: "memory");
 #pragma unroll
         for (int ai = 0; ai < 2; ++ai)
@@ -157,9 +157,9 @@
 #pragma unroll
                 for (int bj = 0; bj < 2; ++bj) { f32x4 v0 = acc[ai][bj][m][0], v1 = acc[ai][bj][m][1];
                     ADD8(v0, v1, xq[ai][m][bj]);
-                    u32x4 w; PACK8(w, v0, v1); *(u32x4*)(ub + (size_t)(ai * HALF + m * 16) * ldc * 2 + lo + bj * 256) = w;
+                    u32x4 w; PACK8(w, v0, v1); *(u32x4*)(ub + (size_t)(ai * HALF + m) * ldc * 2 + lo + bj * 256) = w;
                     ss += (v0[0] * v0[0] + v0[1] * v0[1]) + (v0[2] * v0[2] + v0[3] * v0[3]) + (v1[0] * v1[0] + v1[1] * v1[1]) + (v1[2] * v1[2] + v1[3] * v1[3]); }
-                ss += shx(ss, 16, ln); ss += shx(ss, 32, ln); if (fq == 0) XS[(ai * HALF + wr * 64 + m * 16 + fr) * 4 + wc] = ss; }
+                ss += shx(ss, 16, ln); ss += shx(ss, 32, ln); if (fq == 0) XS[(ai * HALF + wr * 64 + 4 * fr + m) * 4 + wc] = ss; }
         asm volatile("s_waitcnt lgkmcnt(0)" ::: "memory"); __builtin_amdgcn_s_barrier(); asm volatile("" ::: "memory");
         if (fq == 0) {
 #pragma unroll
@@ -173,19 +173,19 @@
     __device__ __forceinline__ void operator()(EPI_ARGS) const {
         const long uo = (long)u.pm * BM * ld + u.pn * BM;
         const char* gb = (const char*)(G + uo); char* ob = (char*)(O + uo);
-        const unsigned lo = (unsigned)((wr * 64 + fr) * ld + wc * 32 + 8 * fq) * 2u;
+        const unsigned lo = (unsigned)((wr * 64 + 4 * fr) * ld + wc * 32 + 8 * fq) * 2u;
 #pragma unroll
         for (int ai = 0; ai < 2; ++ai) {
             u32x4 gq[4][2], oq[4][2];
 #pragma unroll
             for (int m = 0; m < 4; ++m)
 #pragma unroll
-                for (int bj = 0; bj < 2; ++bj) { const size_t ro = (size_t)(ai * HALF + m * 16) * ld * 2; gq[m][bj] = *(const u32x4*)(gb + ro + lo + bj * 256); if (!FIRST) oq[m][bj] = *(const u32x4*)(ob + ro + lo + bj * 256); }
+                for (int bj = 0; bj < 2; ++bj) { const size_t ro = (size_t)(ai * HALF + m) * ld * 2; gq[m][bj] = *(const u32x4*)(gb + ro + lo + bj * 256); if (!FIRST) oq[m][bj] = *(const u32x4*)(ob + ro + lo + bj * 256); }
             asm volatile("" ::: "memory");
 #pragma unroll
             for (int m = 0; m < 4; ++m)
 #pragma unroll
-                for (int bj = 0; bj < 2; ++bj) { const size_t ro = (size_t)(ai * HALF + m * 16) * ld * 2;
+                for (int bj = 0; bj < 2; ++bj) { const size_t ro = (size_t)(ai * HALF + m) * ld * 2;
                     f32x4 v0 = acc[ai][bj][m][0], v1 = acc[ai][bj][m][1];
                     MUL8(v0, v1, gq[m][bj]);
                     if (!FIRST) ADD8(v0, v1, oq[m][bj]);
@@ -199,14 +199,14 @@
     const bf16_t* GA; const bf16_t* GS; bf16_t* O; int ld;
     __device__ __forceinline__ void mid(Acc& acc, const Unit& u, int wr, int wc, int fr, int fq) const {
         const char* ab = (const char*)(GA + ((long)u.pm * BM * ld + u.pn * BM));
-        const unsigned lo = (unsigned)((wr * 64 + fr) * ld + wc * 32 + 8 * fq) * 2u;
+        const unsigned lo = (unsigned)((wr * 64 + 4 * fr) * ld + wc * 32 + 8 * fq) * 2u;
 #pragma unroll
         for (int ai = 0; ai < 2; ++ai) {
             u32x4 aq[4][2];
 #pragma unroll
             for (int m = 0; m < 4; ++m)
 #pragma unroll
-                for (int bj = 0; bj < 2; ++bj) aq[m][bj] = *(const u32x4*)(ab + (size_t)(ai * HALF + m * 16) * ld * 2 + lo + bj * 256);
+                for (int bj = 0; bj < 2; ++bj) aq[m][bj] = *(const u32x4*)(ab + (size_t)(ai * HALF + m) * ld * 2 + lo + bj * 256);
             asm volatile("" ::: "memory");
 #pragma unroll
             for (int m = 0; m < 4; ++m)
@@ -217,19 +217,19 @@
     __device__ __forceinline__ void operator()(EPI_ARGS) const {
         const long uo = (long)u.pm * BM * ld + u.pn * BM;
         const char* gb = (const char*)(GS + uo); char* ob = (char*)(O + uo);
-        const unsigned lo = (unsigned)((wr * 64 + fr) * ld + wc * 32 + 8 * fq) * 2u;
+        const unsigned lo = (unsigned)((wr * 64 + 4 * fr) * ld + wc * 32 + 8 * fq) * 2u;
 #pragma unroll
         for (int ai = 0; ai < 2; ++ai) {
             u32x4 gq[4][2];
 #pragma unroll
             for (int m = 0; m < 4; ++m)
 #pragma unroll
-                for (int bj = 0; bj < 2; ++bj) { const size_t ro = (size_t)(ai * HALF + m * 16) * ld * 2; gq[m][bj] = *(const u32x4*)(gb + ro + lo + bj * 256); }
+                for (int bj = 0; bj < 2; ++bj) { const size_t ro = (size_t)(ai * HALF + m) * ld * 2; gq[m][bj] = *(const u32x4*)(gb + ro + lo + bj * 256); }
             asm volatile("" ::: "memory");
 #pragma unroll
             for (int m = 0; m < 4; ++m)
 #pragma unroll
-                for (int bj = 0; bj < 2; ++bj) { const size_t ro = (size_t)(ai * HALF + m * 16) * ld * 2;
+                for (int bj = 0; bj < 2; ++bj) { const size_t ro = (size_t)(ai * HALF + m) * ld * 2;
                     f32x4 v0 = acc[ai][bj][m][0], v1 = acc[ai][bj][m][1];
                     MUL8(v0, v1, gq[m][bj]);
                     u32x4 w; PACK8(w, v0, v1);
@@ -242,17 +242,17 @@
     bf16_t* U; int ld; const float* bs;
     __device__ __forceinline__ void operator()(EPI_ARGS) const {
         char* ub = (char*)(U + (long)u.z1 * BM * ld + u.z2 * BM);
-        const unsigned lo = (unsigned)((wr * 64 + fr) * ld + wc * 32 + 8 * fq) * 2u;
+        const unsigned lo = (unsigned)((wr * 64 + 4 * fr) * ld + wc * 32 + 8 * fq) * 2u;
         const float* bp = bs + u.z2 * 128 + wr * 64;
         u32x4 uq[2][4][2]; float bq[4];
 #pragma unroll
-        for (int m = 0; m < 4; ++m) bq[m] = bp[m * 16 + fr];
+        for (int m = 0; m < 4; ++m) bq[m] = bp[4 * fr + m];
 #pragma unroll
         for (int ai = 0; ai < 2; ++ai)
 #pragma unroll
             for (int m = 0; m < 4; ++m)
 #pragma unroll
-                for (int bj = 0; bj < 2; ++bj) uq[ai][m][bj] = *(const u32x4*)(ub + (size_t)(ai * HALF + m * 16) * ld * 2 + lo + bj * 256);
+                for (int bj = 0; bj < 2; ++bj) uq[ai][m][bj] = *(const u32x4*)(ub + (size_t)(ai * HALF + m) * ld * 2 + lo + bj * 256);
         asm volatile("" ::: "memory");
 #pragma unroll
         for (int ai = 0; ai < 2; ++ai)
@@ -265,7 +265,7 @@
                     ACT4(u0, gelu_t2); ACT4(u1, gelu_t2);
                     const f32x4 v0 = (acc[ai][bj][m][0] + bq[m]) * u0, v1 = (acc[ai][bj][m][1] + bq[m]) * u1;
                     u32x4 w; PACK8(w, v0, v1);
-                    *(u32x4*)(ub + (size_t)(ai * HALF + m * 16) * ld * 2 + lo + bj * 256) = w; }
+                    *(u32x4*)(ub + (size_t)(ai * HALF + m) * ld * 2 + lo + bj * 256) = w; }
     }
 };
 #define DPP_SHR1 0x111
@@ -288,7 +288,7 @@
         const long uo = (long)u.pm * BM * ld + u.pn * BM;
         const char* ab = (const char*)(A + uo); char* ob = (char*)(O + uo);
         const int ld2 = ld * 2;
-        const unsigned lo = (unsigned)((wr * 64 + fr) * ld + wc * 32 + 8 * fq) * 2u;
+        const unsigned lo = (unsigned)((wr * 64 + 4 * fr) * ld + wc * 32 + 8 * fq) * 2u;
         const unsigned loe = (unsigned)((wr * 64) * ld + wc * 32 + 8 * fq) * 2u;
         const int pm8 = u.pm & 7;
 #pragma unroll
@@ -301,7 +301,7 @@
                 const bool tz = (pm8 == 0) && (ai == 0) && (wr == 0), bz = (pm8 == 7) && (ai == 1) && (wr == 1);
                 u32x4 qc[4], et, eb;
 #pragma unroll
-                for (int m = 0; m < 4; ++m) qc[m] = *(const u32x4*)(ab + (size_t)(ai * HALF + m * 16) * ld2 + lo + bj * 256);
+                for (int m = 0; m < 4; ++m) qc[m] = *(const u32x4*)(ab + (size_t)(ai * HALF + m) * ld2 + lo + bj * 256);
                 et = *(const u32x4*)(ab + (long)(ai * HALF + (tz ? 0 : -1)) * ld2 + loe + bj * 256);
                 eb = *(const u32x4*)(ab + (long)(ai * HALF + (bz ? 63 : 64)) * ld2 + loe + bj * 256);
                 asm volatile("" ::: "memory");
@@ -323,7 +323,7 @@
                     ACT4(c0, gelu_t2); ACT4(c1, gelu_t2);
                     const f32x4 v0 = acc[ai][bj][m][0] * c0, v1 = acc[ai][bj][m][1] * c1;
                     u32x4 w; PACK8(w, v0, v1);
-                    *(u32x4*)(ob + (size_t)(ai * HALF + m * 16) * ld2 + lo + bj * 256) = w; }
+                    *(u32x4*)(ob + (size_t)(ai * HALF + m) * ld2 + lo + bj * 256) = w; }
                 asm volatile("" ::: "memory"); }
         }
     }
@@ -351,32 +351,34 @@
             if (fr == 15) { *(PG8_LAS f32x4*)(E + (blk * 2 + 1) * HALF + cl) = acc[ai][0][3][0]; *(PG8_LAS f32x4*)(E + (blk * 2 + 1) * HALF + cl + 4) = acc[ai][0][3][1]; } }
         asm volatile("s_waitcnt lgkmcnt(0)" ::: "memory"); __builtin_amdgcn_s_barrier(); asm volatile("" ::: "memory");
         char* ob = (char*)(O + (long)u.pm * BM * ldo + ch0);
-        const unsigned lo = (unsigned)((wr * 64 + fr) * ldo) * 2u;
+        const unsigned lo = (unsigned)((wr * 64 + 4 * fr) * ldo) * 2u;
 #define DPPF(old, src, ctrl) __uint_as_float((unsigned)__builtin_amdgcn_update_dpp((int)__float_as_uint(old), (int)__float_as_uint(src), ctrl, 0xF, 0xF, false))
 #pragma unroll
         for (int ai = 0; ai < 2; ++ai) { const int blk = ai * 2 + wr;
             f32x4 et0 = (f32x4){0.f, 0.f, 0.f, 0.f}, et1 = et0, eb0 = et0, eb1 = et0;
             if (blk > 0) { et0 = *(const PG8_LAS f32x4*)(E + ((blk - 1) * 2 + 1) * HALF + cl); et1 = *(const PG8_LAS f32x4*)(E + ((blk - 1) * 2 + 1) * HALF + cl + 4); }
             if (blk < 3) { eb0 = *(const PG8_LAS f32x4*)(E + ((blk + 1) * 2 + 0) * HALF + cl); eb1 = *(const PG8_LAS f32x4*)(E + ((blk + 1) * 2 + 0) * HALF + cl + 4); }
+            f32x4 pe0, pe1, ne0, ne1;
+#pragma unroll
+            for (int e = 0; e < 4; ++e) { pe0[e] = DPPF(et0[e], acc[ai][0][3][0][e], DPP_SHR1); pe1[e] = DPPF(et1[e], acc[ai][0][3][1][e], DPP_SHR1);
+                                          ne0[e] = DPPF(eb0[e], acc[ai][0][0][0][e], DPP_SHL1); ne1[e] = DPPF(eb1[e], acc[ai][0][0][1][e], DPP_SHL1); }
 #pragma unroll
             for (int m = 0; m < 4; ++m) {
-                const f32x4 c0 = acc[ai][0][m][0], c1 = acc[ai][0][m][1]; f32x4 p0, p1, n0, n1;
-#pragma unroll
-                for (int e = 0; e < 4; ++e) {
-                    const float X0 = (m == 0) ? et0[e] : DPPF(0.f, acc[ai][0][m > 0 ? m - 1 : 0][0][e], DPP_ROR1), X1 = (m == 0) ? et1[e] : DPPF(0.f, acc[ai][0][m > 0 ? m - 1 : 0][1][e], DPP_ROR1);
-                    p0[e] = DPPF(X0, c0[e], DPP_SHR1); p1[e] = DPPF(X1, c1[e], DPP_SHR1);
-                    const float Y0 = (m == 3) ? eb0[e] : DPPF(0.f, acc[ai][0][m < 3 ? m + 1 : 3][0][e], DPP_ROR15), Y1 = (m == 3) ? eb1[e] : DPPF(0.f, acc[ai][0][m < 3 ? m + 1 : 3][1][e], DPP_ROR15);
-                    n0[e] = DPPF(Y0, c0[e], DPP_SHL1); n1[e] = DPPF(Y1, c1[e], DPP_SHL1); }
+                const f32x4 c0 = acc[ai][0][m][0], c1 = acc[ai][0][m][1];
+                const f32x4 p0 = (m == 0) ? pe0 : acc[ai][0][m > 0 ? m - 1 : 0][0], p1 = (m == 0) ? pe1 : acc[ai][0][m > 0 ? m - 1 : 0][1];
+                const f32x4 n0 = (m == 3) ? ne0 : acc[ai][0][m < 3 ? m + 1 : 3][0], n1 = (m == 3) ? ne1 : acc[ai][0][m < 3 ? m + 1 : 3][1];
                 f32x4 g0 = cba + w0a * p0 + w1a * c0 + w2a * n0, g1 = cbb + w0b * p1 + w1b * c1 + w2b * n1;
                 ACT4(g0, gelu_t2); ACT4(g1, gelu_t2);
                 const f32x4 v0 = acc[ai][1][m][0] * g0, v1 = acc[ai][1][m][1] * g1;
                 u32x4 w; PACK8(w, v0, v1);
-                *(u32x4*)(ob + (size_t)(ai * HALF + m * 16) * ldo * 2 + lo) = w; } }
+                *(u32x4*)(ob + (size_t)(ai * HALF + m) * ldo * 2 + lo) = w; } }
 #undef DPPF
-        if (wr == 0 && fr < 2) { float* ea = EA + ((size_t)u.pm * 4 + fr) * ldo + ch0; *(f32x4*)ea = acc[0][0][0][0]; *(f32x4*)(ea + 4) = acc[0][0][0][1];
-            if (fr == 0) { float* eb = EB + ((size_t)u.pm * 2 + 0) * ldo + ch0; *(f32x4*)eb = acc[0][1][0][0]; *(f32x4*)(eb + 4) = acc[0][1][0][1]; } }
-        if (wr == 1 && fr >= 14) { float* ea = EA + ((size_t)u.pm * 4 + 2 + (fr - 14)) * ldo + ch0; *(f32x4*)ea = acc[1][0][3][0]; *(f32x4*)(ea + 4) = acc[1][0][3][1];
-            if (fr == 15) { float* eb = EB + ((size_t)u.pm * 2 + 1) * ldo + ch0; *(f32x4*)eb = acc[1][1][3][0]; *(f32x4*)(eb + 4) = acc[1][1][3][1]; } }
+        if (wr == 0 && fr == 0) { float* ea = EA + ((size_t)u.pm * 4 + 0) * ldo + ch0; *(f32x4*)ea = acc[0][0][0][0]; *(f32x4*)(ea + 4) = acc[0][0][0][1];
+            *(f32x4*)(ea + ldo) = acc[0][0][1][0]; *(f32x4*)(ea + ldo + 4) = acc[0][0][1][1];
+            float* eb = EB + ((size_t)u.pm * 2 + 0) * ldo + ch0; *(f32x4*)eb = acc[0][1][0][0]; *(f32x4*)(eb + 4) = acc[0][1][0][1]; }
+        if (wr == 1 && fr == 15) { float* ea = EA + ((size_t)u.pm * 4 + 2) * ldo + ch0; *(f32x4*)ea = acc[1][0][2][0]; *(f32x4*)(ea + 4) = acc[1][0][2][1];
+            *(f32x4*)(ea + ldo) = acc[1][0][3][0]; *(f32x4*)(ea + ldo + 4) = acc[1][0][3][1];
+            float* eb = EB + ((size_t)u.pm * 2 + 1) * ldo + ch0; *(f32x4*)eb = acc[1][1][3][0]; *(f32x4*)(eb + 4) = acc[1][1][3][1]; }
     }
 };
 struct EpiSoftmax {
@@ -385,7 +387,7 @@
     __device__ __forceinline__ void operator()(EPI_ARGS) const {
         PG8_LAS f32x2* X = (PG8_LAS f32x2*)xl;
         float mw[2][4], rsr[2][4]; const int ln = fq * 16 + fr;
-        ROW_RS8(rsr, stats, u.z1 * rows_per_z + u.pm * BM + wr * 64 + fr);
+        ROW_RS8(rsr, stats, u.z1 * rows_per_z + u.pm * BM + wr * 64 + 4 * fr);
 #pragma unroll
         for (int ai = 0; ai < 2; ++ai)
 #pragma unroll
@@ -407,20 +409,20 @@
                         for (int e = 0; e < 4; ++e) { const float p = __builtin_amdgcn_exp2f(acc[ai][bj][m][n][e] - mx); acc[ai][bj][m][n][e] = p; s += p; }
                 s += shx(s, 16, ln); s += shx(s, 32, ln);
                 mw[ai][m] = mx;
-                if (fq == 0) X[(ai * HALF + wr * 64 + m * 16 + fr) * 4 + wc] = (f32x2){mx, s};
+                if (fq == 0) X[(ai * HALF + wr * 64 + 4 * fr + m) * 4 + wc] = (f32x2){mx, s};
             }
         asm volatile("s_waitcnt lgkmcnt(0)" ::: "memory"); __builtin_amdgcn_s_barrier(); asm volatile("" ::: "memory");
         char* ub = (char*)(P + (long)u.z1 * cS1 + (long)u.pm * BM * ldc + u.pn * BM);
-        const unsigned lo = (unsigned)((wr * 64 + fr) * ldc + wc * 32 + 8 * fq) * 2u;
+        const unsigned lo = (unsigned)((wr * 64 + 4 * fr) * ldc + wc * 32 + 8 * fq) * 2u;
 #pragma unroll
         for (int ai = 0; ai < 2; ++ai)
 #pragma unroll
-            for (int m = 0; m < 4; ++m) { const int r = ai * HALF + wr * 64 + m * 16 + fr;
+            for (int m = 0; m < 4; ++m) { const int r = ai * HALF + wr * 64 + 4 * fr + m;
                 const f32x2 a = X[r * 4 + 0], b = X[r * 4 + 1], c = X[r * 4 + 2], d = X[r * 4 + 3];
                 const float mt = fmaxf(fmaxf(a.x, b.x), fmaxf(c.x, d.x));
                 const float l = a.y * __builtin_amdgcn_exp2f(a.x - mt) + b.y * __builtin_amdgcn_exp2f(b.x - mt) + c.y * __builtin_amdgcn_exp2f(c.x - mt) + d.y * __builtin_amdgcn_exp2f(d.x - mt);
                 const float f = __builtin_amdgcn_exp2f(mw[ai][m] - mt) / l;
-                char* rb = ub + (size_t)(ai * HALF + m * 16) * ldc * 2;
+                char* rb = ub + (size_t)(ai * HALF + m) * ldc * 2;
 #pragma unroll
                 for (int bj = 0; bj < 2; ++bj) { const f32x4 v0 = acc[ai][bj][m][0] * f, v1 = acc[ai][bj][m][1] * f; u32x4 w; PACK8(w, v0, v1);
                     *(u32x4*)(rb + lo + bj * 256) = w; } }
@@ -435,7 +437,8 @@
     unsigned voffA[2], voffB[2];
 #pragma unroll
     for (int i = 0; i < 2; ++i) { int R, C; stage_rc(tid * 16 + i * 8192, R, C); const int Rb = Epi::PERM ? ((R & ~31) + perm32(R & 31)) : R;
-        voffA[i] = (unsigned)(R * g.lda + C) * 2u; voffB[i] = (unsigned)(Rb * g.ldb + C) * 2u; }
+        const int Ra = Epi::PERM ? ((R & ~63) + 4 * (R & 15) + ((R >> 4) & 3)) : R;
+        voffA[i] = (unsigned)(Ra * g.lda + C) * 2u; voffB[i] = (unsigned)(Rb * g.ldb + C) * 2u; }
     const size_t kstep = (size_t)(BK * 2);
     const size_t hstepA = (size_t)HALF * g.lda * 2, hstepB = (size_t)HALF * g.ldb * 2;
     const unsigned ldsw = (unsigned)wid * 1024u;
@@ -467,9 +470,9 @@
     float prc[8];
 #pragma unroll
     for (int k = 0; k < 8; ++k) prc[k] = 1.0f;
-    if constexpr (Epi::PRE) { const float* pb = E.pre_base(cur) + wr * 64 + fr;
-#pragma unroll
-        for (int k = 0; k < 8; ++k) prc[k] = pb[(k >> 2) * HALF + (k & 3) * 16]; }
+    if constexpr (Epi::PRE) { const float* pb = E.pre_base(cur) + wr * 64 + 4 * fr;
+#pragma unroll
+        for (int k = 0; k < 8; ++k) prc[k] = pb[(k >> 2) * HALF + (k & 3)]; }
     const char* cA = a_tile(g, cur); const char* cB = b_tile(g, cur);
     PG8_STAGE(PG8_SB(0, 0), cB, voffB); PG8_STAGE(PG8_SB(0, 1), cB + hstepB, voffB); PG8_STAGE(PG8_SA(0, 0), cA, voffA); PG8_STAGE(PG8_SA(0, 1), cA + hstepA, voffA);
     if (wr == 1) PG8_BAR;
@@ -503,9 +506,9 @@
           float prn[8];
 #pragma unroll
           for (int k = 0; k < 8; ++k) prn[k] = 1.0f;
-          if constexpr (Epi::PRE) { if (has_next) { const float* pb = E.pre_base(nxt) + wr * 64 + frE;
-#pragma unroll
-              for (int k = 0; k < 8; ++k) prn[k] = pb[(k >> 2) * HALF + (k & 3) * 16]; } }
+          if constexpr (Epi::PRE) { if (has_next) { const float* pb = E.pre_base(nxt) + wr * 64 + 4 * frE;
+#pragma unroll
+              for (int k = 0; k < 8; ++k) prn[k] = pb[(k >> 2) * HALF + (k & 3)]; } }
           E(acc, cur, wr, wc, frE, fqE, xl, prc);
           if constexpr (Epi::PRE) {
 #pragma unroll
```

Result: no change. 24.83 ms (-0.2%).
